# Kernel tuning notes

Measured on AMD Instinct MI355X. Metric: run time of the kernel, lower is better.

## Reference

```python
"""Hybrid chunk-causal streaming encoder: one inference step through DEPTH=4 layers.

Layers 0,2 (even): one combined input projection feeds two parallel head groups,
  A = chunked gMLP spatial gating (8 groups x 128 channels, 128-position blocks,
      chunk-causal lower-triangular W_s), and
  B = stick-breaking attention (16 heads x 64, strictly causal, no positions);
  their outputs are concatenated into one output projection.
Layers 1,3 (odd): RWKV-7 time mixing (32 heads x 64, per-token wkv recurrence,
  value residual from the first RWKV layer).
Every layer: x <- LN(alpha*x + mixer(x)); x <- LN(alpha*x + ConvFFN(x));
  x <- x + sigmoid(x @ Wg) * (p[i] @ Wp)   (per-layer input embedding).

Inputs: x_prompt (BATCH,SEQ,D_MODEL), x_sample (DEC_BATCH,DEC_SEQ,D_MODEL),
  cache_sb_k, cache_sb_v (N_EVEN,DEC_BATCH,PAST_LEN,B_HEADS,B_HEAD_DIM),
  state_rwkv_wkv (N_ODD,DEC_BATCH,C_HEADS,C_HEAD_DIM,C_HEAD_DIM) indexed [value,key],
  state_rwkv_shift (N_ODD,DEC_BATCH,D_MODEL), state_ffn_conv (DEPTH,DEC_BATCH,CONV_W-1,D_FF),
  p_prompt (DEPTH,BATCH,SEQ,PLE_DIM), p_sample (DEPTH,DEC_BATCH,DEC_SEQ,PLE_DIM), weights.
Returns (y_prompt (BATCH,SEQ,D_MODEL), y_sample (DEC_BATCH,DEC_SEQ,D_MODEL),
  new_sb_k_prompt, new_sb_v_prompt (N_EVEN,BATCH,SEQ,B_HEADS,B_HEAD_DIM),
  new_wkv_prompt (N_ODD,BATCH,C_HEADS,C_HEAD_DIM,C_HEAD_DIM), new_shift_prompt (N_ODD,BATCH,D_MODEL),
  new_conv_prompt (DEPTH,BATCH,CONV_W-1,D_FF),
  new_sb_k_sample, new_sb_v_sample (N_EVEN,DEC_BATCH,DEC_SEQ,B_HEADS,B_HEAD_DIM),
  new_gmlp_v_sample (N_EVEN,DEC_BATCH,DEC_SEQ,A_HEADS,A_DIM),
  new_wkv_sample (N_ODD,DEC_BATCH,C_HEADS,C_HEAD_DIM,C_HEAD_DIM), new_shift_sample (N_ODD,DEC_BATCH,D_MODEL),
  new_conv_sample (DEPTH,DEC_BATCH,CONV_W-1,D_FF)).
"""
import jax
import jax.numpy as jnp
from jax import lax

D_MODEL = 2048
BATCH = 1
SEQ = 8192
DEPTH = 4
DEC_BATCH = 16
DEC_SEQ = 64
PAST_LEN = 2048

CHUNK = 64
A_WIDTH = D_MODEL // 2
A_HEADS = 8
A_DIM = A_WIDTH // A_HEADS
A_BLOCK = 128
B_HEAD_DIM = 64
B_WIDTH = D_MODEL // 2
B_HEADS = B_WIDTH // B_HEAD_DIM
SB_QBLOCK = 128
EVEN_IN = 2 * A_WIDTH + 3 * B_WIDTH
EVEN_MIX = A_WIDTH + B_WIDTH
C_HEAD_DIM = 64
C_HEADS = D_MODEL // C_HEAD_DIM
C_DECAY_LORA = 96
C_ICLR_LORA = 96
C_VRES_LORA = 64
C_GATE_LORA = 256
C_GN_EPS = 64e-5
D_FF = ((8 * D_MODEL // 3 + 255) // 256) * 256
CONV_W = 3
PLE_DIM = 256
LN_EPS = 1e-5
DN_ALPHA = (2 * DEPTH) ** 0.25
DN_BETA = (8 * DEPTH) ** -0.25
N_EVEN = (DEPTH + 1) // 2
N_ODD = DEPTH // 2


def _layernorm(x, g, b, eps=LN_EPS):
    xf = x.astype(jnp.float32)
    mu = xf.mean(-1, keepdims=True)
    var = jnp.square(xf - mu).mean(-1, keepdims=True)
    return ((xf - mu) * lax.rsqrt(var + eps) * g + b).astype(x.dtype)


def _chunk_mask(n):
    i = jnp.arange(n)
    return (i[:, None] // CHUNK) >= (i[None, :] // CHUNK)


def _spatial_gate(u, vn, w_s, b_s):
    n = u.shape[2]
    w = jnp.where(_chunk_mask(n)[None], w_s[:, :n, :n], 0.0)
    mixed = jnp.einsum('hts,bnshc->bnthc', w, vn) + b_s[:, :n].T[None, None, :, :, None]
    return u * mixed


def _even_project(x, w_in, lnv_g, lnv_b):
    bsz, t, _ = x.shape
    h = x @ w_in
    z_a = jax.nn.gelu(h[..., :2 * A_WIDTH])
    u = z_a[..., :A_WIDTH]
    va = _layernorm(z_a[..., A_WIDTH:], lnv_g, lnv_b)
    o = 2 * A_WIDTH
    q = h[..., o:o + B_WIDTH].reshape(bsz, t, B_HEADS, B_HEAD_DIM)
    k = h[..., o + B_WIDTH:o + 2 * B_WIDTH].reshape(bsz, t, B_HEADS, B_HEAD_DIM)
    v = h[..., o + 2 * B_WIDTH:].reshape(bsz, t, B_HEADS, B_HEAD_DIM)
    return u, va, q, k, v


def _stick_breaking(q, k, v, q_pos):
    f32 = jnp.float32
    z = jnp.einsum('bqhd,bkhd->bhqk', q.astype(f32), k.astype(f32)) * (B_HEAD_DIM ** -0.5)
    k_pos = jnp.arange(k.shape[1])
    mask = k_pos[None, :] < q_pos[:, None]
    log_fail = jnp.where(mask, jax.nn.log_sigmoid(-z), 0.0)
    incl = lax.cumsum(log_fail, axis=3, reverse=True)
    after = jnp.concatenate([incl[..., 1:], jnp.zeros_like(incl[..., :1])], axis=-1)
    wts = jnp.where(mask, jnp.exp(jax.nn.log_sigmoid(z) + after), 0.0)
    return jnp.einsum('bhqk,bkhd->bqhd', wts, v.astype(f32)).astype(v.dtype)


def _stick_breaking_prompt(q, k, v):
    bsz, t, h, d = q.shape
    nb = t // SB_QBLOCK
    qb = q.reshape(bsz, nb, SB_QBLOCK, h, d).transpose(1, 0, 2, 3, 4)
    starts = jnp.arange(nb) * SB_QBLOCK

    def one_block(args):
        qi, s = args
        return _stick_breaking(qi, k, v, s + jnp.arange(SB_QBLOCK))

    out = lax.map(one_block, (qb, starts))
    return out.transpose(1, 0, 2, 3, 4).reshape(bsz, t, h, d)


def _even_mixer_prompt(x, w_in, lnv_g, lnv_b, w_s, b_s, w_o):
    bsz, t, _ = x.shape
    u, va, q, k, v = _even_project(x, w_in, lnv_g, lnv_b)
    nb = t // A_BLOCK
    blk = lambda a: a.reshape(bsz, nb, A_BLOCK, A_HEADS, A_DIM)
    a_out = _spatial_gate(blk(u), blk(va), w_s, b_s).reshape(bsz, t, A_WIDTH)
    b_out = _stick_breaking_prompt(q, k, v).reshape(bsz, t, B_WIDTH)
    out = jnp.concatenate([a_out, b_out], axis=-1) @ w_o
    return out, k, v


def _even_mixer_sample(x, k_cache, v_cache, w_in, lnv_g, lnv_b, w_s, b_s, w_o):
    bsz, t, _ = x.shape
    u, va, q, k, v = _even_project(x, w_in, lnv_g, lnv_b)
    blk = lambda a: a.reshape(bsz, 1, t, A_HEADS, A_DIM)
    a_out = _spatial_gate(blk(u), blk(va), w_s, b_s).reshape(bsz, t, A_WIDTH)
    past = k_cache.shape[1]
    k_all = jnp.concatenate([k_cache.astype(k.dtype), k], axis=1)
    v_all = jnp.concatenate([v_cache.astype(v.dtype), v], axis=1)
    b_out = _stick_breaking(q, k_all, v_all, past + jnp.arange(t)).reshape(bsz, t, B_WIDTH)
    out = jnp.concatenate([a_out, b_out], axis=-1) @ w_o
    return out, k, v, va.reshape(bsz, t, A_HEADS, A_DIM)


def _wkv7_scan(r, w, k, v, a, b, s0):
    f32 = jnp.float32

    def step(s, inp):
        r_t, w_t, k_t, v_t, a_t, b_t = inp
        sa = jnp.einsum('bhij,bhj->bhi', s, a_t)
        s = s * w_t[:, :, None, :] + sa[..., None] * b_t[:, :, None, :] + v_t[..., None] * k_t[:, :, None, :]
        return s, jnp.einsum('bhij,bhj->bhi', s, r_t)

    tm = lambda a_: jnp.moveaxis(a_.astype(f32), 1, 0)
    s_fin, y = lax.scan(step, s0.astype(f32), (tm(r), tm(w), tm(k), tm(v), tm(a), tm(b)))
    return jnp.moveaxis(y, 0, 1), s_fin


def _rwkv7(x, x_last, s0, v_first, vres, mu, w_r, w_k, w_v, w_o, w0, w1, w2,
           a0, a1, a2, g1, g2, k_k, k_a, r_k, gn_g, gn_b):
    bsz, t, d = x.shape
    f32 = jnp.float32
    x_prev = jnp.concatenate([x_last[:, None, :].astype(x.dtype), x[:, :-1]], axis=1)
    xx = x_prev - x
    xr, xw, xk, xv, xa, xg = (x + xx * mu[j] for j in range(6))
    r = xr @ w_r
    k = xk @ w_k
    v = xv @ w_v
    log_w = -jax.nn.softplus(-(w0 + jnp.tanh(xw @ w1) @ w2)) - 0.5
    if vres is None:
        v_first = v
    else:
        v0, v1, v2 = vres
        v = v + (v_first - v) * jax.nn.sigmoid(v0 + (xv @ v1) @ v2)
    a = jax.nn.sigmoid(a0 + (xa @ a1) @ a2)
    g = jax.nn.sigmoid(xg @ g1) @ g2
    hv = lambda z: z.astype(f32).reshape(bsz, t, C_HEADS, C_HEAD_DIM)
    kk = hv(k * k_k)
    kk = kk / jnp.maximum(jnp.sqrt(jnp.sum(kk * kk, axis=-1, keepdims=True)), 1e-12)
    k = k * (1 + (a - 1) * k_a)
    rh, kh, vh, ah = hv(r), hv(k), hv(v), hv(a)
    decay = jnp.exp(-jnp.exp(hv(log_w)))
    y, s_fin = _wkv7_scan(rh, decay, kh, vh, -kk, kk * ah, s0)
    mu_y = y.mean(-1, keepdims=True)
    var_y = jnp.square(y - mu_y).mean(-1, keepdims=True)
    y = ((y - mu_y) * lax.rsqrt(var_y + C_GN_EPS)).reshape(bsz, t, d) * gn_g + gn_b
    bonus = jnp.sum(rh * kh * r_k, axis=-1, keepdims=True) * vh
    y = y + bonus.reshape(bsz, t, d)
    out = (y * g).astype(x.dtype) @ w_o
    return out, s_fin, x[:, -1], v_first


def _conv_ffn(x, conv_prev, w_in, conv_w, conv_b, w_out):
    t = x.shape[1]
    h = x @ w_in
    hg, hu = h[..., :D_FF], h[..., D_FF:]
    hp = jnp.concatenate([conv_prev.astype(hg.dtype), hg], axis=1)
    hc = conv_b
    for j in range(CONV_W):
        hc = hc + hp[:, j:j + t] * conv_w[j]
    out = (jax.nn.gelu(hc) * hu) @ w_out
    return out, hp[:, t:]


def _trunk(x, p, W, sb_k_cache, sb_v_cache, wkv0, shift0, conv0):
    is_prompt = sb_k_cache is None
    new_k, new_v, new_va, new_wkv, new_shift, new_conv = [], [], [], [], [], []
    v_first = None
    for i in range(DEPTH):
        j = i // 2
        if i % 2 == 0:
            args = (W['even_w_in'][j], W['even_lnv_g'][j], W['even_lnv_b'][j],
                    W['even_w_s'][j], W['even_b_s'][j], W['even_w_o'][j])
            if is_prompt:
                mix, k, v = _even_mixer_prompt(x, *args)
            else:
                mix, k, v, va = _even_mixer_sample(x, sb_k_cache[j], sb_v_cache[j], *args)
                new_va.append(va)
            new_k.append(k)
            new_v.append(v)
        else:
            vres = None if j == 0 else (W['c_v0'][j - 1], W['c_v1'][j - 1], W['c_v2'][j - 1])
            mix, s_fin, last, v_first = _rwkv7(
                x, shift0[j], wkv0[j], v_first, vres, W['c_mu'][j], W['c_w_r'][j], W['c_w_k'][j],
                W['c_w_v'][j], W['c_w_o'][j], W['c_w0'][j], W['c_w1'][j], W['c_w2'][j],
                W['c_a0'][j], W['c_a1'][j], W['c_a2'][j], W['c_g1'][j], W['c_g2'][j],
                W['c_k_k'][j], W['c_k_a'][j], W['c_r_k'][j], W['c_gn_g'][j], W['c_gn_b'][j])
            new_wkv.append(s_fin)
            new_shift.append(last)
        x = _layernorm(DN_ALPHA * x + mix, W['ln1_g'][i], W['ln1_b'][i])
        f, conv_rows = _conv_ffn(x, conv0[i], W['ffn_w_in'][i], W['ffn_conv_w'][i],
                                 W['ffn_conv_b'][i], W['ffn_w_out'][i])
        new_conv.append(conv_rows)
        x = _layernorm(DN_ALPHA * x + f, W['ln2_g'][i], W['ln2_b'][i])
        x = x + jax.nn.sigmoid(x @ W['ple_gate'][i]) * (p[i] @ W['ple_proj'][i])
    st = lambda l: jnp.stack(l) if l else None
    return x, st(new_k), st(new_v), st(new_va), st(new_wkv), st(new_shift), st(new_conv)


def setup_inputs(seed: int = 0) -> dict:
    key = jax.random.key(seed)
    keys = jax.random.split(key, 64)
    ctr = [0]

    def nk():
        kk = keys[ctr[0]]
        ctr[0] += 1
        return kk

    def nrm(shape, scale=1.0):
        return jax.random.normal(nk(), shape, jnp.float32) * scale

    def gain(shape):
        return 1.0 + nrm(shape, 0.02)

    f = D_MODEL ** -0.5
    in_col_scale = jnp.concatenate([jnp.ones((2 * A_WIDTH + 2 * B_WIDTH,), jnp.float32),
                                    jnp.full((B_WIDTH,), DN_BETA, jnp.float32)])
    return {
        'x_prompt': nrm((BATCH, SEQ, D_MODEL)),
        'x_sample': nrm((DEC_BATCH, DEC_SEQ, D_MODEL)),
        'cache_sb_k': nrm((N_EVEN, DEC_BATCH, PAST_LEN, B_HEADS, B_HEAD_DIM)),
        'cache_sb_v': nrm((N_EVEN, DEC_BATCH, PAST_LEN, B_HEADS, B_HEAD_DIM), DN_BETA),
        'state_rwkv_wkv': nrm((N_ODD, DEC_BATCH, C_HEADS, C_HEAD_DIM, C_HEAD_DIM), 0.3),
        'state_rwkv_shift': nrm((N_ODD, DEC_BATCH, D_MODEL)),
        'state_ffn_conv': nrm((DEPTH, DEC_BATCH, CONV_W - 1, D_FF), DN_BETA),
        'p_prompt': nrm((DEPTH, BATCH, SEQ, PLE_DIM)),
        'p_sample': nrm((DEPTH, DEC_BATCH, DEC_SEQ, PLE_DIM)),
        'even_w_in': nrm((N_EVEN, D_MODEL, EVEN_IN), f) * in_col_scale,
        'even_lnv_g': gain((N_EVEN, A_WIDTH)),
        'even_lnv_b': nrm((N_EVEN, A_WIDTH), 0.02),
        'even_w_s': nrm((N_EVEN, A_HEADS, A_BLOCK, A_BLOCK), 0.5 * A_BLOCK ** -0.5),
        'even_b_s': gain((N_EVEN, A_HEADS, A_BLOCK)),
        'even_w_o': nrm((N_EVEN, EVEN_MIX, D_MODEL), DN_BETA * EVEN_MIX ** -0.5),
        'c_mu': jax.random.uniform(nk(), (N_ODD, 6, D_MODEL), jnp.float32),
        'c_w_r': nrm((N_ODD, D_MODEL, D_MODEL), f),
        'c_w_k': nrm((N_ODD, D_MODEL, D_MODEL), f),
        'c_w_v': nrm((N_ODD, D_MODEL, D_MODEL), f * DN_BETA),
        'c_w_o': nrm((N_ODD, D_MODEL, D_MODEL), f * DN_BETA),
        'c_w0': nrm((N_ODD, D_MODEL), 1.0),
        'c_w1': nrm((N_ODD, D_MODEL, C_DECAY_LORA), f),
        'c_w2': nrm((N_ODD, C_DECAY_LORA, D_MODEL), 0.5 * C_DECAY_LORA ** -0.5),
        'c_a0': nrm((N_ODD, D_MODEL), 0.5),
        'c_a1': nrm((N_ODD, D_MODEL, C_ICLR_LORA), f),
        'c_a2': nrm((N_ODD, C_ICLR_LORA, D_MODEL), 0.5 * C_ICLR_LORA ** -0.5),
        'c_v0': nrm((N_ODD - 1, D_MODEL), 0.5),
        'c_v1': nrm((N_ODD - 1, D_MODEL, C_VRES_LORA), f),
        'c_v2': nrm((N_ODD - 1, C_VRES_LORA, D_MODEL), 0.5 * C_VRES_LORA ** -0.5),
        'c_g1': nrm((N_ODD, D_MODEL, C_GATE_LORA), f),
        'c_g2': nrm((N_ODD, C_GATE_LORA, D_MODEL), C_GATE_LORA ** -0.5),
        'c_k_k': 0.85 + nrm((N_ODD, D_MODEL), 0.02),
        'c_k_a': gain((N_ODD, D_MODEL)),
        'c_r_k': nrm((N_ODD, C_HEADS, C_HEAD_DIM), 0.1),
        'c_gn_g': gain((N_ODD, D_MODEL)),
        'c_gn_b': nrm((N_ODD, D_MODEL), 0.02),
        'ffn_w_in': nrm((DEPTH, D_MODEL, 2 * D_FF), f * DN_BETA),
        'ffn_conv_w': nrm((DEPTH, CONV_W, D_FF), CONV_W ** -0.5),
        'ffn_conv_b': nrm((DEPTH, D_FF), 0.02),
        'ffn_w_out': nrm((DEPTH, D_FF, D_MODEL), DN_BETA * D_FF ** -0.5),
        'ln1_g': gain((DEPTH, D_MODEL)),
        'ln1_b': nrm((DEPTH, D_MODEL), 0.02),
        'ln2_g': gain((DEPTH, D_MODEL)),
        'ln2_b': nrm((DEPTH, D_MODEL), 0.02),
        'ple_proj': nrm((DEPTH, PLE_DIM, D_MODEL), PLE_DIM ** -0.5),
        'ple_gate': nrm((DEPTH, D_MODEL, D_MODEL), f),
    }


def reference(x_prompt, x_sample, cache_sb_k, cache_sb_v, state_rwkv_wkv, state_rwkv_shift,
              state_ffn_conv, p_prompt, p_sample, even_w_in, even_lnv_g, even_lnv_b, even_w_s,
              even_b_s, even_w_o, c_mu, c_w_r, c_w_k, c_w_v, c_w_o, c_w0, c_w1, c_w2, c_a0, c_a1,
              c_a2, c_v0, c_v1, c_v2, c_g1, c_g2, c_k_k, c_k_a, c_r_k, c_gn_g, c_gn_b, ffn_w_in,
              ffn_conv_w, ffn_conv_b, ffn_w_out, ln1_g, ln1_b, ln2_g, ln2_b, ple_proj, ple_gate):
    W = dict(even_w_in=even_w_in, even_lnv_g=even_lnv_g, even_lnv_b=even_lnv_b, even_w_s=even_w_s,
             even_b_s=even_b_s, even_w_o=even_w_o, c_mu=c_mu, c_w_r=c_w_r, c_w_k=c_w_k,
             c_w_v=c_w_v, c_w_o=c_w_o, c_w0=c_w0, c_w1=c_w1, c_w2=c_w2, c_a0=c_a0, c_a1=c_a1,
             c_a2=c_a2, c_v0=c_v0, c_v1=c_v1, c_v2=c_v2, c_g1=c_g1, c_g2=c_g2, c_k_k=c_k_k,
             c_k_a=c_k_a, c_r_k=c_r_k, c_gn_g=c_gn_g, c_gn_b=c_gn_b, ffn_w_in=ffn_w_in,
             ffn_conv_w=ffn_conv_w, ffn_conv_b=ffn_conv_b, ffn_w_out=ffn_w_out, ln1_g=ln1_g,
             ln1_b=ln1_b, ln2_g=ln2_g, ln2_b=ln2_b, ple_proj=ple_proj, ple_gate=ple_gate)
    bp = x_prompt.shape[0]
    wkv_zero = jnp.zeros((N_ODD, bp, C_HEADS, C_HEAD_DIM, C_HEAD_DIM), jnp.float32)
    shift_zero = jnp.zeros((N_ODD, bp, D_MODEL), x_prompt.dtype)
    conv_zero = jnp.zeros((DEPTH, bp, CONV_W - 1, D_FF), x_prompt.dtype)
    y_prompt, k_p, v_p, _, wkv_p, shift_p, conv_p = _trunk(
        x_prompt, p_prompt, W, None, None, wkv_zero, shift_zero, conv_zero)
    y_sample, k_s, v_s, va_s, wkv_s, shift_s, conv_s = _trunk(
        x_sample, p_sample, W, cache_sb_k, cache_sb_v, state_rwkv_wkv, state_rwkv_shift, state_ffn_conv)
    return (y_prompt, y_sample, k_p, v_p, wkv_p, shift_p, conv_p, k_s, v_s, va_s, wkv_s, shift_s, conv_s)
```

## Files before the change

kernel.hip:

```cpp
#include <hip/hip_runtime.h>
#include <cstdio>
#include <cstdint>

#ifndef MK_ONE_LAUNCH
#define MK_ONE_LAUNCH 1
#endif

namespace pg8 {
#define PG8_LAS __attribute__((address_space(3)))
typedef unsigned short bf16_t;
typedef short bf16x8 __attribute__((ext_vector_type(8)));
typedef float f32x4 __attribute__((ext_vector_type(4)));
typedef unsigned u32x4 __attribute__((ext_vector_type(4)));
typedef unsigned u32x2 __attribute__((ext_vector_type(2)));
constexpr int BM = 256, BK = 64, HALF = 128, HTB = HALF * BK * 2  , STAGE_BYTES = 8 * HTB, NXCD = 8, WGM = 8;

__host__ __device__ __forceinline__ int lds_byte(int r, int c) { const int st = (r >> 4) * 2 + (c >> 5), rr = r & 15, cc = c & 31, ob = rr * 64 + cc * 2; return st * 1024 + (ob ^ (((ob >> 9) & 1) << 5)); }
__host__ __device__ __forceinline__ void stage_rc(int b, int& R, int& C) { const int st = b / 1024, sb = b % 1024, swz = sb ^ (((sb >> 9) & 1) << 5); R = (st >> 1) * 16 + swz / 64; C = (st & 1) * 32 + (swz % 64) / 2; }
__host__ __device__ __forceinline__ int perm32(int rho) { const int n = rho >> 4, i = rho & 15; return 8 * (i >> 2) + 4 * n + (i & 3); }

struct Unit { int pm, pn, k0, nt, sp; };
struct Gemm { const bf16_t* A; const bf16_t* Bt; int M, N, K, lda; unsigned long long asel0, asel1; size_t asel_stride; };
__device__ __forceinline__ const char* a_base(const Gemm& g, const Unit& u) {
    size_t off = 0;
    if (g.asel_stride) { const unsigned sel = (unsigned)(((u.pn < 16) ? (g.asel0 >> (4 * u.pn)) : (g.asel1 >> (4 * (u.pn & 15)))) & 15ull); off = (size_t)sel * g.asel_stride; }
    return (const char*)(g.A + off) + (size_t)u.pm * ((size_t)BM * g.lda * 2) + (size_t)u.k0 * 2;
}

__host__ __device__ __forceinline__ void tile_of(int wgid, int nM, int nN, Unit& u) {
    const int nwg = nM * nN; { const int q = nwg / NXCD, r = nwg % NXCD, xcd = wgid % NXCD, off = wgid / NXCD; wgid = (xcd < r ? xcd * (q + 1) : r * (q + 1) + (xcd - r) * q) + off; }
    const int nig = WGM * nN, gid = wgid / nig, fm = gid * WGM, gsz = (nM - fm) < WGM ? (nM - fm) : WGM;
    u.pm = fm + ((wgid % nig) % gsz); u.pn = (wgid % nig) / gsz; u.k0 = 0; u.nt = -1; u.sp = 0;
}
struct StaticOrder {
    int nM, nN, nwg, G, c;
    __host__ __device__ void init(int M, int N, int G_, int c_) { nM = M / BM; nN = N / BM; nwg = nM * nN; G = G_; c = c_; }
    __host__ __device__ bool next(int i, Unit& u) const { const long L = (long)i * G + c; if (L >= nwg) return false; tile_of((int)L, nM, nN, u); return true; }
    __device__ __forceinline__ void a_ready(const Unit&) const {}
    __device__ __forceinline__ void done(const Unit&) const {}
};
struct SplitOrder {
    int G, c, nchunk;
    __host__ __device__ void init(int K, int G_, int c_) { G = G_; c = c_; nchunk = K / 128; }
    __host__ __device__ bool next(int i, Unit& u) const {
        const long L = (long)i * G + c;
        if (L < 256) { tile_of((int)L, 32, 8, u); return true; }
        const int v = (int)(L - 256); if (v >= 256) return false;
        const int tile = v & 31, s = v >> 5, c0 = (nchunk * s) >> 3, c1 = (nchunk * (s + 1)) >> 3;
        u.pm = 32 + (tile >> 3); u.pn = tile & 7; u.k0 = c0 * 128; u.nt = (c1 - c0) * 2; u.sp = s; return true;
    }
    __device__ __forceinline__ void a_ready(const Unit&) const {}
    __device__ __forceinline__ void done(const Unit&) const {}
};

__device__ __forceinline__ unsigned cvt_pk_bf16(float lo, float hi) { unsigned r; asm volatile("v_cvt_pk_bf16_f32 %0, %1, %2" : "=v"(r) : "v"(lo), "v"(hi)); return r; }

template <class Epi, class Sched, bool ALIGN_EPI = false>
__device__ __forceinline__ void gemm_phase(PG8_LAS unsigned char* lds, const Gemm g, const Sched& S, const Epi& E) {
    int tid_ = threadIdx.x; asm volatile("" : "+v"(tid_));
    const int tid = tid_, wid = __builtin_amdgcn_readfirstlane(tid >> 6), lane = tid & 63, wr = wid >> 2, wc = wid & 3, fr = lane & 15, fq = lane >> 4;
    const int K = g.K, nt = K / BK, lda = g.lda;
    unsigned voffA[2], voffB[2];
#pragma unroll
    for (int i = 0; i < 2; ++i) { int R, C; stage_rc(tid * 16 + i * 8192, R, C); const int Rb = Epi::PERM ? ((R & ~31) + perm32(R & 31)) : R;
        voffA[i] = (unsigned)(R * lda + C) * 2u; voffB[i] = (unsigned)(Rb * K + C) * 2u; }
    const size_t kstep = (size_t)(BK * 2);
    const size_t hstepA = (size_t)HALF * lda * 2, hstepB = (size_t)HALF * K * 2;
    const size_t tstepB = 2 * hstepB;
    const unsigned ldsw = (unsigned)wid * 1024u;
    const int aoff = lds_byte(wr * 64 + fr, fq * 8), boff = lds_byte(wc * 32 + fr, fq * 8);
#define PG8_SA(b, h) (((b) * 2 + (h)) * HTB)
#define PG8_SB(b, h) ((4 + (b) * 2 + (h)) * HTB)
#define PG8_STAGE(bufoff, gbase, voff) do { _Pragma("unroll") for (int _i = 0; _i < 2; ++_i) \
        __builtin_amdgcn_global_load_lds((const unsigned*)((const char*)(gbase) + (voff)[_i]), (PG8_LAS unsigned*)(lds + (bufoff) + ldsw + _i * 8192), 16, 0, 0); } while (0)
#define PG8_LDA(dst, b, h) do { _Pragma("unroll") for (int m = 0; m < 4; ++m) _Pragma("unroll") for (int k = 0; k < 2; ++k) dst[m][k] = *(const PG8_LAS bf16x8*)(lds + PG8_SA(b, h) + aoff + m * 2048 + k * 1024); } while (0)
#define PG8_LDB(dst, b, h) do { _Pragma("unroll") for (int n = 0; n < 2; ++n) _Pragma("unroll") for (int k = 0; k < 2; ++k) dst[n][k] = *(const PG8_LAS bf16x8*)(lds + PG8_SB(b, h) + boff + n * 2048 + k * 1024); } while (0)
#define PG8_MMA(ai, bj, At, Bt) do { __builtin_amdgcn_s_setprio(1); _Pragma("unroll") for (int m = 0; m < 4; ++m) _Pragma("unroll") for (int n = 0; n < 2; ++n) _Pragma("unroll") for (int k = 0; k < 2; ++k) \
        acc[ai][bj][m][n] = __builtin_amdgcn_mfma_f32_16x16x32_bf16(Bt[n][k], At[m][k], acc[ai][bj][m][n], 0, 0, 0); __builtin_amdgcn_s_setprio(0); } while (0)
#define PG8_WAIT_V(n) asm volatile("s_waitcnt vmcnt(" #n ")" ::: "memory")
#define PG8_WAIT_L(n) asm volatile("s_waitcnt lgkmcnt(" #n ")" ::: "memory")
#define PG8_BAR __builtin_amdgcn_s_barrier()
#define PG8_SCHED __builtin_amdgcn_sched_barrier(0)
    Unit cur, nxt; int ui = 0;
    if (!S.next(0, cur)) return;
    f32x4 acc[2][2][4][2];
#pragma unroll
    for (int a = 0; a < 2; ++a)
#pragma unroll
        for (int b = 0; b < 2; ++b)
#pragma unroll
            for (int m = 0; m < 4; ++m)
#pragma unroll
                for (int n = 0; n < 2; ++n) acc[a][b][m][n] = (f32x4){0.f, 0.f, 0.f, 0.f};
    bf16x8 At[4][2], B0[2][2], B1[2][2];
    const char* cA = a_base(g, cur); const char* cB = (const char*)g.Bt + (size_t)cur.pn * tstepB + (size_t)cur.k0 * 2;
    S.a_ready(cur);
    PG8_STAGE(PG8_SB(0, 0), cB, voffB); PG8_STAGE(PG8_SB(0, 1), cB + hstepB, voffB); PG8_STAGE(PG8_SA(0, 0), cA, voffA); PG8_STAGE(PG8_SA(0, 1), cA + hstepA, voffA);
    if (wr == 1) PG8_BAR;
    PG8_WAIT_V(2); PG8_BAR;
    PG8_STAGE(PG8_SB(1, 0), cB + kstep, voffB); PG8_STAGE(PG8_SA(1, 0), cA + kstep, voffA); PG8_STAGE(PG8_SB(1, 1), cB + hstepB + kstep, voffB);
    PG8_WAIT_V(6); PG8_BAR;
    for (;;) {
        const bool has_next = S.next(ui + 1, nxt);
        const char* nA = has_next ? a_base(g, nxt) : cA; const char* nB = has_next ? (const char*)g.Bt + (size_t)nxt.pn * tstepB + (size_t)nxt.k0 * 2 : cB;
        const int unt = cur.nt < 0 ? nt : cur.nt;
#pragma unroll 1
        for (int t = 0; t < unt; t += 2) {
            const bool last = (t == unt - 2);
            const char* a1 = cA + (size_t)(t + 1) * kstep;
            const char* a2 = last ? nA : cA + (size_t)(t + 2) * kstep; const char* b2 = last ? nB : cB + (size_t)(t + 2) * kstep;
            const char* a3 = a2 + kstep; const char* b3 = b2 + kstep;
            if (last && has_next) S.a_ready(nxt);
            PG8_LDB(B0, 0, 0); PG8_LDB(B1, 0, 1); PG8_SCHED; PG8_LDA(At, 0, 0); PG8_STAGE(PG8_SA(1, 1), a1 + hstepA, voffA);
            PG8_WAIT_V(8); PG8_WAIT_L(0); PG8_BAR; PG8_MMA(0, 0, At, B0); PG8_MMA(0, 1, At, B1); PG8_BAR; PG8_SCHED;
            PG8_LDA(At, 0, 1); PG8_STAGE(PG8_SB(0, 0), b2, voffB); PG8_STAGE(PG8_SB(0, 1), b2 + hstepB, voffB); PG8_STAGE(PG8_SA(0, 0), a2, voffA);
            PG8_WAIT_V(8); PG8_WAIT_L(0); PG8_BAR; PG8_MMA(1, 0, At, B0); PG8_MMA(1, 1, At, B1); PG8_BAR; PG8_SCHED;
            PG8_LDB(B0, 1, 0); PG8_LDB(B1, 1, 1); PG8_SCHED; PG8_LDA(At, 1, 0); PG8_STAGE(PG8_SA(0, 1), a2 + hstepA, voffA);
            PG8_WAIT_V(8); PG8_WAIT_L(0); PG8_BAR; PG8_MMA(0, 0, At, B0); PG8_MMA(0, 1, At, B1); PG8_BAR; PG8_SCHED;
            PG8_LDA(At, 1, 1); PG8_STAGE(PG8_SB(1, 0), b3, voffB); PG8_STAGE(PG8_SB(1, 1), b3 + hstepB, voffB); PG8_STAGE(PG8_SA(1, 0), a3, voffA);
            PG8_WAIT_V(8); PG8_WAIT_L(0); PG8_BAR; PG8_MMA(1, 0, At, B0); PG8_MMA(1, 1, At, B1); PG8_BAR; PG8_SCHED;
        }
        if constexpr (ALIGN_EPI) { if (wr == 0) PG8_BAR; }
        E(acc, cur, wr, wc, fr, fq); S.done(cur);
        if (!has_next) break;
#pragma unroll
        for (int a = 0; a < 2; ++a)
#pragma unroll
            for (int b = 0; b < 2; ++b)
#pragma unroll
                for (int m = 0; m < 4; ++m)
#pragma unroll
                    for (int n = 0; n < 2; ++n) acc[a][b][m][n] = (f32x4){0.f, 0.f, 0.f, 0.f};
        cur = nxt; cA = nA; cB = nB; ++ui;
        if constexpr (ALIGN_EPI) { if (wr == 1) PG8_BAR; }
    }
    PG8_WAIT_V(0);
    if constexpr (!ALIGN_EPI) { if (wr == 0) PG8_BAR; }
    PG8_BAR;
#undef PG8_SA
#undef PG8_SB
#undef PG8_STAGE
#undef PG8_LDA
#undef PG8_LDB
#undef PG8_MMA
#undef PG8_WAIT_V
#undef PG8_WAIT_L
#undef PG8_BAR
#undef PG8_SCHED
}
}

constexpr int NWAVES = 8, NTHREADS = 512;
constexpr int D = 2048, MP = 8192, MS = 1024, M = MP + MS;
constexpr int AW = 1024, EVEN_IN = 5120, DFF = 5632, PLE = 256;
constexpr int N_O1 = 7168, N_O2 = 8192;
constexpr float ALPHA = 1.6817928305074292f;
constexpr float LN_EPS = 1e-5f, GN_EPS = 64e-5f;
constexpr float SB_THRESH = 100.0f;

constexpr size_t OFF_YP = 0, OFF_YS = 16777216, OFF_KP = 18874368, OFF_VP = 35651584, OFF_WKVP = 52428800, OFF_SHP = 52690944, OFF_CVP = 52695040,
                 OFF_KS = 52740096, OFF_VS = 54837248, OFF_VAS = 56934400, OFF_WKVS = 59031552, OFF_SHS = 63225856, OFF_CVS = 63291392, OUT_END = 64012288;

enum { I_XP = 0, I_XS, I_CK, I_CV, I_WKV, I_SHIFT, I_CONV, I_PP, I_PS, I_EWIN, I_LNVG, I_LNVB, I_EWS, I_EBS, I_EWO, I_MU, I_CWR, I_CWK, I_CWV, I_CWO, I_W0, I_W1, I_W2,
       I_A0, I_A1, I_A2, I_V0, I_V1, I_V2, I_G1, I_G2, I_KK, I_KA, I_RK, I_GNG, I_GNB, I_FWIN, I_FCW, I_FCB, I_FWOUT, I_LN1G, I_LN1B, I_LN2G, I_LN2B, I_PLEP, I_PLEG, N_IN };

constexpr size_t MiB = 1u << 20;
constexpr size_t WS_CTL = 0, CTL_ZERO_BYTES = 1 * MiB;
constexpr size_t SZ_WIN = 5120ull * 2048 * 2, SZ_W22 = 2048ull * 2048 * 2, SZ_W1T = 7168ull * 2048 * 2, SZ_W2T = 8192ull * 256 * 2, SZ_FIN = 11264ull * 2048 * 2, SZ_FOUT = 2048ull * 5632 * 2, SZ_WP = 2048ull * 256 * 2;
constexpr size_t WS_WIN = 1 * MiB, WS_WOE = WS_WIN + 2 * SZ_WIN, WS_W1T = WS_WOE + 2 * SZ_W22, WS_W2T = WS_W1T + 2 * SZ_W1T, WS_WOC = WS_W2T + 2 * SZ_W2T,
                 WS_FIN = WS_WOC + 2 * SZ_W22, WS_FOUT = WS_FIN + 4 * SZ_FIN, WS_WG = WS_FOUT + 4 * SZ_FOUT, WS_WP = WS_WG + 4 * SZ_W22, WS_WEND = WS_WP + 4 * SZ_WP;
constexpr size_t SZ_X32 = (size_t)M * D * 4, SZ_X16 = (size_t)M * D * 2, SZ_PB = (size_t)M * PLE * 2, SZ_H16 = (size_t)M * 1024 * 2, SZ_FF16 = (size_t)M * DFF * 2, SZ_H1 = (size_t)M * 512 * 2;
constexpr size_t WS_X = WS_WEND, WS_XB = WS_X + SZ_X32, WS_Y = WS_XB + 2 * SZ_X16,
                 WS_PB = WS_Y + SZ_X32, WS_V1 = WS_PB + 4 * SZ_PB, WS_SCR = WS_V1 + SZ_X32;
constexpr size_t WS_U = WS_SCR, WS_ZV = WS_U + SZ_H16, WS_QF = WS_ZV + SZ_H16, WS_AO = WS_QF + 2 * SZ_H16, WS_EVEN_END = WS_AO + SZ_X16;
constexpr size_t WS_MIX = WS_SCR, WS_R = WS_MIX + 6 * SZ_X16, WS_K = WS_R + SZ_X32, WS_V3 = WS_K + SZ_X32, WS_H1 = WS_V3 + SZ_X32, WS_WD = WS_H1 + SZ_H1, WS_AA = WS_WD + SZ_X32,
                 WS_VG = WS_AA + SZ_X16, WS_GG = WS_VG + SZ_X16, WS_ODD_END = WS_GG + SZ_X16, WS_YS = WS_MIX, WS_YG = WS_MIX + SZ_X32;
constexpr size_t SZ_SLAB = (size_t)MS * D * 4, WS_SLAB = WS_ODD_END;
constexpr size_t WS_HG = WS_SCR, WS_HU = WS_HG + SZ_FF16, WS_ACT = WS_HU + SZ_FF16, WS_PPF = WS_ACT + SZ_FF16, WS_FFN_END = WS_PPF + SZ_X32;
constexpr size_t WS_END = WS_SLAB + 7 * SZ_SLAB;
static_assert(WS_FFN_END <= WS_SLAB && WS_EVEN_END <= WS_SLAB, "overlays below the slabs");
static_assert(WS_END <= 1568358400ull, "workspace map exceeds the guaranteed d_ws size");
constexpr int CW_BAR = 4096;

constexpr int LDS_BYTES = 147456;
constexpr int LDSCTL_OFF = LDS_BYTES - 256;

#define GAS __attribute__((address_space(1)))
#define LAS __attribute__((address_space(3)))
typedef unsigned short bf16;
typedef unsigned v4u __attribute__((ext_vector_type(4)));
typedef unsigned v2u __attribute__((ext_vector_type(2)));
typedef float f32x4 __attribute__((ext_vector_type(4)));
typedef float f32x2 __attribute__((ext_vector_type(2)));
#define LDS_WAIT() asm volatile("s_waitcnt lgkmcnt(0)" ::: "memory")
#define VM_WAIT() asm volatile("s_waitcnt vmcnt(0)" ::: "memory")
using pg8::cvt_pk_bf16;
__device__ __forceinline__ float bf_lo(unsigned w) { return __uint_as_float(w << 16); }
__device__ __forceinline__ float bf_hi(unsigned w) { return __uint_as_float(w & 0xffff0000u); }
__device__ __forceinline__ float sigmoid_f(float x) { return 1.f / (1.f + __expf(-x)); }
__device__ __forceinline__ float tanh_f(float x) { return 1.f - 2.f / (1.f + __expf(2.f * x)); }
__device__ __forceinline__ float gelu_f(float x) { const float u = 0.7978845608028654f * (x + 0.044715f * x * x * x); return x / (1.f + __expf(-2.f * u)); }
__device__ __forceinline__ f32x4 gelu4(f32x4 v) { return (f32x4){gelu_f(v.x), gelu_f(v.y), gelu_f(v.z), gelu_f(v.w)}; }
__device__ __forceinline__ v2u pk4(f32x4 v) { v2u r; r.x = cvt_pk_bf16(v.x, v.y); r.y = cvt_pk_bf16(v.z, v.w); return r; }
__device__ __forceinline__ float fma_s(float a, float b, float c) { float r; asm("v_fma_f32 %0, %1, %2, %3" : "=v"(r) : "v"(a), "v"(b), "v"(c)); return r; }
__device__ __forceinline__ float mul_s(float a, float b) { float r; asm("v_mul_f32_e32 %0, %1, %2" : "=v"(r) : "v"(a), "v"(b)); return r; }
template <int CTRL> __device__ __forceinline__ float dpp_f(float x) { return __builtin_bit_cast(float, __builtin_amdgcn_update_dpp(0, __builtin_bit_cast(int, x), CTRL, 0xF, 0xF, true)); }
__device__ __forceinline__ float reduce8(float x) { x += dpp_f<0xB1>(x); x += dpp_f<0x4E>(x); x += dpp_f<0x141>(x); return x; }
__device__ __forceinline__ float reduce16(float x) { x = reduce8(x); x += dpp_f<0x140>(x); return x; }
__device__ __forceinline__ float wave_sum(float x) { x = reduce16(x); x += __shfl_xor(x, 16); x += __shfl_xor(x, 32); return x; }

#define XLAS LAS
#define XB_TMO      128
#define XB_XCNT(j)  (256  + 64 * (j))
#define XB_XSUB(j)  (1280 + 64 * (j))
#define XB_XGEN(j)  (2304 + 64 * (j))
#define XB_TOP      3328
#define XB_TOPGEN   3392
#define XCD_BAR_WORDS 3456
#define XB_SPIN_CAP (1u << 18)
__device__ __forceinline__ unsigned xb_ld(unsigned* p)              { return __hip_atomic_load(p, __ATOMIC_RELAXED, __HIP_MEMORY_SCOPE_AGENT); }
__device__ __forceinline__ unsigned xb_add(unsigned* p, unsigned v) { return __hip_atomic_fetch_add(p, v, __ATOMIC_RELAXED, __HIP_MEMORY_SCOPE_AGENT); }
__device__ __forceinline__ unsigned xb_xcc_id() { return (unsigned)__builtin_amdgcn_s_getreg((3 << 11) | 20) & 0xFu; }
#define XB_SPIN(cond, bar) do { unsigned _sp = 0; while (cond) { __builtin_amdgcn_s_sleep(1); \
    if ((++_sp & 255u) == 0u) { if (xb_ld(&(bar)[XB_TMO])) break; if (_sp > XB_SPIN_CAP) { atomicAdd(&(bar)[XB_TMO], 1u); break; } } } } while (0)
struct XcdBarrier { unsigned* bar; unsigned x; volatile LAS unsigned* st; };
__device__ __forceinline__ XcdBarrier xcd_barrier_post(unsigned* bar, volatile LAS unsigned* st) {
    XcdBarrier b; b.bar = bar; b.x = xb_xcc_id(); b.st = st;
    if (threadIdx.x == 0) (void)xb_add(&bar[XB_XCNT(b.x)], 1u);
    return b;
}
__device__ __forceinline__ void xcd_barrier_complete(unsigned* bar, unsigned x, unsigned& nloc, unsigned& nx) {
    const unsigned G = gridDim.x * gridDim.y * gridDim.z;
    unsigned sum, cnt, mine, sp = 0u;
    for (;;) {
        sum = 0u; cnt = 0u; mine = 0u;
#pragma unroll
        for (unsigned j = 0; j < 16; ++j) { const unsigned c = xb_ld(&bar[XB_XCNT(j)]); sum += c; cnt += (c > 0u) ? 1u : 0u; mine = (j == x) ? c : mine; }
        if (sum == G) break;
        __builtin_amdgcn_s_sleep(1);
        if ((++sp & 255u) == 0u) { if (xb_ld(&bar[XB_TMO])) break; if (sp > XB_SPIN_CAP) { atomicAdd(&bar[XB_TMO], 1u); break; } }
    }
    nloc = mine > 0u ? mine : 1u; nx = cnt > 0u ? cnt : 1u;
}
__device__ __forceinline__ void xcd_barrier(const XcdBarrier& b) {
    asm volatile("s_waitcnt vmcnt(0)" ::: "memory");
    __syncthreads();
    if (threadIdx.x == 0) {
        unsigned* bar = b.bar;
        __builtin_amdgcn_s_waitcnt(0);
        unsigned nloc = b.st[0], nx = b.st[1];
        if (nloc == 0u) { xcd_barrier_complete(bar, b.x, nloc, nx); b.st[0] = nloc; b.st[1] = nx; }
        const unsigned old = xb_add(&bar[XB_XSUB(b.x)], 1u);
        const unsigned gen = old / nloc;
        if (old + 1u == (gen + 1u) * nloc) {
            __builtin_amdgcn_fence(__ATOMIC_RELEASE, "agent");
            asm volatile("s_waitcnt vmcnt(0)" ::: "memory");
            const unsigned og = xb_add(&bar[XB_TOP], 1u);
            const unsigned tg = og / nx;
            if (og + 1u == (tg + 1u) * nx) xb_add(&bar[XB_TOPGEN], 1u);
            else XB_SPIN(xb_ld(&bar[XB_TOPGEN]) == tg, bar);
            __builtin_amdgcn_fence(__ATOMIC_ACQUIRE, "agent");
            xb_add(&bar[XB_XGEN(b.x)], 1u);
            asm volatile("s_waitcnt vmcnt(0)" ::: "memory");
        } else {
            XB_SPIN(xb_ld(&bar[XB_XGEN(b.x)]) == gen, bar);
            __builtin_amdgcn_fence(__ATOMIC_ACQUIRE, "agent");
            asm volatile("s_waitcnt vmcnt(0)" ::: "memory");
        }
    }
    __syncthreads();
}

struct Args { const float* in[N_IN]; float* out; unsigned char* ws; int ph_lo, ph_hi; };

__device__ __forceinline__ const float* inp(const Args& a, int i) { int k = i; asm volatile("" : "+s"(k)); return a.in[k]; }
__device__ __forceinline__ unsigned char* wsp(const Args& a) { size_t z = 0; asm volatile("" : "+s"(z)); return a.ws + z; }
__device__ __forceinline__ float* outp(const Args& a) { size_t z = 0; asm volatile("" : "+s"(z)); return a.out + z; }

__device__ __forceinline__ bool seq_start(int m) { return m == 0 || (m >= MP && ((m - MP) & 63) == 0); }

template <class F> __device__ __forceinline__ void epi_each(const f32x4 (&acc)[2][2][4][2], const pg8::Unit& u, int wr, int wc, int fr, int fq, F&& f) {
#pragma unroll
    for (int ai = 0; ai < 2; ++ai)
#pragma unroll
        for (int m = 0; m < 4; ++m) { const int row = u.pm * 256 + ai * 128 + wr * 64 + m * 16 + fr;
#pragma unroll
            for (int bj = 0; bj < 2; ++bj)
#pragma unroll
                for (int n = 0; n < 2; ++n) f(row, u.pn * 256 + bj * 128 + wc * 32 + n * 16 + fq * 4, acc[ai][bj][m][n]);
            asm volatile("" ::: "memory"); }
}
template <class F> __device__ __forceinline__ void epi_each8(const f32x4 (&acc)[2][2][4][2], const pg8::Unit& u, int wr, int wc, int fr, int fq, F&& f) {
#pragma unroll
    for (int ai = 0; ai < 2; ++ai)
#pragma unroll
        for (int m = 0; m < 4; ++m) { const int row = u.pm * 256 + ai * 128 + wr * 64 + m * 16 + fr;
#pragma unroll
            for (int bj = 0; bj < 2; ++bj) f(row, u.pn * 256 + bj * 128 + wc * 32 + fq * 8, acc[ai][bj][m][0], acc[ai][bj][m][1]);
            asm volatile("" ::: "memory"); }
}

struct EpiEvenIn {
    static constexpr bool PERM = false;
    bf16* U; bf16* ZV; float* QF; float* out; int j;
    __device__ __forceinline__ void operator()(const f32x4 (&acc)[2][2][4][2], const pg8::Unit& u, int wr, int wc, int fr, int fq) const {
        const int grp = u.pn >> 2;
        if (grp == 0) epi_each(acc, u, wr, wc, fr, fq, [&](int row, int col, f32x4 v) { *(v2u*)(U + (size_t)row * 1024 + col) = pk4(gelu4(v)); });
        else if (grp == 1) epi_each(acc, u, wr, wc, fr, fq, [&](int row, int col, f32x4 v) { *(v2u*)(ZV + (size_t)row * 1024 + (col - 1024)) = pk4(gelu4(v)); });
        else if (grp == 2) epi_each(acc, u, wr, wc, fr, fq, [&](int row, int col, f32x4 v) { *(f32x4*)(QF + (size_t)row * 1024 + (col - 2048)) = v; });
        else { float* bp = out + (grp == 3 ? OFF_KP : OFF_VP) + (size_t)j * MP * 1024; float* bs = out + (grp == 3 ? OFF_KS : OFF_VS) + (size_t)j * MS * 1024; const int c0 = grp == 3 ? 3072 : 4096;
            epi_each(acc, u, wr, wc, fr, fq, [&](int row, int col, f32x4 v) { float* d = row < MP ? bp + (size_t)row * 1024 : bs + (size_t)(row - MP) * 1024; *(f32x4*)(d + (col - c0)) = v; }); }
    }
};
struct EpiResid {
    static constexpr bool PERM = false;
    const float* X; float* Y; float* SL;
    __device__ __forceinline__ void operator()(const f32x4 (&acc)[2][2][4][2], const pg8::Unit& u, int wr, int wc, int fr, int fq) const {
        if (u.sp == 0) epi_each(acc, u, wr, wc, fr, fq, [&](int row, int col, f32x4 v) { const size_t o = (size_t)row * D + col; const f32x4 x = *(const f32x4*)(X + o); *(f32x4*)(Y + o) = x * ALPHA + v; });
        else { float* sl = SL + (size_t)(u.sp - 1) * MS * D; epi_each(acc, u, wr, wc, fr, fq, [&](int row, int col, f32x4 v) { *(f32x4*)(sl + (size_t)(row - MP) * D + col) = v; }); }
    }
};
struct EpiFfnIn {
    static constexpr bool PERM = true;
    bf16* HG; bf16* HU; float* out; int layer;
    __device__ __forceinline__ void operator()(const f32x4 (&acc)[2][2][4][2], const pg8::Unit& u, int wr, int wc, int fr, int fq) const {
        if (u.pn < 22) { float* cp = out + OFF_CVP + (size_t)layer * 2 * DFF; float* cs = out + OFF_CVS + (size_t)layer * 16 * 2 * DFF;
            epi_each8(acc, u, wr, wc, fr, fq, [&](int row, int col, f32x4 v0, f32x4 v1) {
                v4u w; w.x = cvt_pk_bf16(v0.x, v0.y); w.y = cvt_pk_bf16(v0.z, v0.w); w.z = cvt_pk_bf16(v1.x, v1.y); w.w = cvt_pk_bf16(v1.z, v1.w);
                *(v4u*)(HG + (size_t)row * DFF + col) = w;
                float* d = nullptr;
                if (row < MP) { if (row >= MP - 2) d = cp + (size_t)(row - (MP - 2)) * DFF; }
                else { const int t = (row - MP) & 63, b = (row - MP) >> 6; if (t >= 62) d = cs + ((size_t)b * 2 + (t - 62)) * DFF; }
                if (d) { *(f32x4*)(d + col) = v0; *(f32x4*)(d + col + 4) = v1; } }); }
        else epi_each8(acc, u, wr, wc, fr, fq, [&](int row, int col, f32x4 v0, f32x4 v1) {
                v4u w; w.x = cvt_pk_bf16(v0.x, v0.y); w.y = cvt_pk_bf16(v0.z, v0.w); w.z = cvt_pk_bf16(v1.x, v1.y); w.w = cvt_pk_bf16(v1.z, v1.w);
                *(v4u*)(HU + (size_t)row * DFF + (col - DFF)) = w; });
    }
};
struct EpiF32 {
    static constexpr bool PERM = false;
    float* C; int ldc;
    __device__ __forceinline__ void operator()(const f32x4 (&acc)[2][2][4][2], const pg8::Unit& u, int wr, int wc, int fr, int fq) const {
        epi_each(acc, u, wr, wc, fr, fq, [&](int row, int col, f32x4 v) { *(f32x4*)(C + (size_t)row * ldc + col) = v; });
    }
};
struct EpiPle {
    static constexpr bool PERM = false;
    float* X; bf16* XB; const float* PPF; float* yout;
    __device__ __forceinline__ void operator()(const f32x4 (&acc)[2][2][4][2], const pg8::Unit& u, int wr, int wc, int fr, int fq) const {
        epi_each(acc, u, wr, wc, fr, fq, [&](int row, int col, f32x4 v) { const size_t o = (size_t)row * D + col; const f32x4 x = *(const f32x4*)(X + o), pp = *(const f32x4*)(PPF + o);
            f32x4 r; r.x = x.x + sigmoid_f(v.x) * pp.x; r.y = x.y + sigmoid_f(v.y) * pp.y; r.z = x.z + sigmoid_f(v.z) * pp.z; r.w = x.w + sigmoid_f(v.w) * pp.w;
            *(f32x4*)(X + o) = r; *(v2u*)(XB + o) = pk4(r); if (yout) *(f32x4*)(yout + o) = r; });
    }
};
struct EpiO1 {
    static constexpr bool PERM = false;
    float* R; float* K; float* V; bf16* H1;
    __device__ __forceinline__ void operator()(const f32x4 (&acc)[2][2][4][2], const pg8::Unit& u, int wr, int wc, int fr, int fq) const {
        const int pn = u.pn;
        if (pn < 8) epi_each(acc, u, wr, wc, fr, fq, [&](int row, int col, f32x4 v) { *(f32x4*)(R + (size_t)row * D + col) = v; });
        else if (pn < 16) epi_each(acc, u, wr, wc, fr, fq, [&](int row, int col, f32x4 v) { *(f32x4*)(K + (size_t)row * D + (col - 2048)) = v; });
        else if (pn < 24) epi_each(acc, u, wr, wc, fr, fq, [&](int row, int col, f32x4 v) { *(f32x4*)(V + (size_t)row * D + (col - 4096)) = v; });
        else {
            const int t = pn - 24; const int lim = t == 3 ? 256 : (t == 2 ? 64 : 96), off = t == 3 ? 256 : 96 * t; const bool ident = (t == 1 || t == 2); const float c1 = t == 0 ? -2.f : -1.f, m = t == 0 ? 2.f : 1.f, ad = t == 0 ? -1.f : 0.f;
            epi_each(acc, u, wr, wc, fr, fq, [&](int row, int col, f32x4 v) { const int lc = col - pn * 256; if (lc < lim) { f32x4 o = v;
                if (!ident) { o.x = m / (1.f + __expf(c1 * v.x)) + ad; o.y = m / (1.f + __expf(c1 * v.y)) + ad; o.z = m / (1.f + __expf(c1 * v.z)) + ad; o.w = m / (1.f + __expf(c1 * v.w)) + ad; }
                *(v2u*)(H1 + (size_t)row * 512 + off + lc) = pk4(o); } }); }
    }
};
struct EpiO2 {
    static constexpr bool PERM = false;
    float* WD; bf16* AA; bf16* VG; bf16* GG; const float* w0; const float* a0; const float* v0;
    __device__ __forceinline__ void operator()(const f32x4 (&acc)[2][2][4][2], const pg8::Unit& u, int wr, int wc, int fr, int fq) const {
        const int grp = u.pn >> 3;
        if (grp == 0) epi_each(acc, u, wr, wc, fr, fq, [&](int row, int col, f32x4 v) { const f32x4 b = *(const f32x4*)(w0 + col); f32x4 r;
            r.x = __expf(-0.6065306597126334f * sigmoid_f(b.x + v.x)); r.y = __expf(-0.6065306597126334f * sigmoid_f(b.y + v.y)); r.z = __expf(-0.6065306597126334f * sigmoid_f(b.z + v.z)); r.w = __expf(-0.6065306597126334f * sigmoid_f(b.w + v.w));
            *(f32x4*)(WD + (size_t)row * D + col) = r; });
        else if (grp == 1) epi_each(acc, u, wr, wc, fr, fq, [&](int row, int col, f32x4 v) { const int c = col - 2048; const f32x4 b = *(const f32x4*)(a0 + c);
            f32x4 r = (f32x4){sigmoid_f(b.x + v.x), sigmoid_f(b.y + v.y), sigmoid_f(b.z + v.z), sigmoid_f(b.w + v.w)}; *(v2u*)(AA + (size_t)row * D + c) = pk4(r); });
        else if (grp == 2) { if (v0) epi_each(acc, u, wr, wc, fr, fq, [&](int row, int col, f32x4 v) { const int c = col - 4096; const f32x4 b = *(const f32x4*)(v0 + c);
            f32x4 r = (f32x4){sigmoid_f(b.x + v.x), sigmoid_f(b.y + v.y), sigmoid_f(b.z + v.z), sigmoid_f(b.w + v.w)}; *(v2u*)(VG + (size_t)row * D + c) = pk4(r); }); }
        else epi_each(acc, u, wr, wc, fr, fq, [&](int row, int col, f32x4 v) { const int c = col - 6144; *(v2u*)(GG + (size_t)row * D + c) = pk4(v); });
    }
};

struct Ctx { int tid, lane, wave, gw, NGW, gtid, NT; LAS unsigned char* lds; };
__device__ __forceinline__ Ctx make_ctx(LAS unsigned char* lds) { Ctx c; int t = threadIdx.x; asm volatile("" : "+v"(t)); c.tid = t; c.lane = t & 63; c.wave = __builtin_amdgcn_readfirstlane(t >> 6); c.lds = lds;
    c.gw = blockIdx.x * NWAVES + c.wave; c.NGW = gridDim.x * NWAVES; c.gtid = blockIdx.x * NTHREADS + t; c.NT = gridDim.x * NTHREADS; return c; }

struct TJD { int src_idx; unsigned long long src_off, dst_off; int K, N, row_off; };
#define TJ_ODD(j)  {I_EWIN, (unsigned long long)(j) * 2048 * 5120, WS_WIN + (j) * SZ_WIN, 2048, 5120, 0}, {I_EWO, (unsigned long long)(j) * 2048 * 2048, WS_WOE + (j) * SZ_W22, 2048, 2048, 0}, \
    {I_CWR, (unsigned long long)(j) * 2048 * 2048, WS_W1T + (j) * SZ_W1T, 2048, 2048, 0}, {I_CWK, (unsigned long long)(j) * 2048 * 2048, WS_W1T + (j) * SZ_W1T, 2048, 2048, 2048}, {I_CWV, (unsigned long long)(j) * 2048 * 2048, WS_W1T + (j) * SZ_W1T, 2048, 2048, 4096}, \
    {I_W1, (unsigned long long)(j) * 2048 * 96, WS_W1T + (j) * SZ_W1T, 2048, 96, 6144}, {I_A1, (unsigned long long)(j) * 2048 * 96, WS_W1T + (j) * SZ_W1T, 2048, 96, 6400}, {I_G1, (unsigned long long)(j) * 2048 * 256, WS_W1T + (j) * SZ_W1T, 2048, 256, 6912}, \
    {I_CWO, (unsigned long long)(j) * 2048 * 2048, WS_WOC + (j) * SZ_W22, 2048, 2048, 0}
#define TJ_FFN(i)  {I_FWIN, (unsigned long long)(i) * 2048 * 11264, WS_FIN + (i) * SZ_FIN, 2048, 11264, 0}, {I_FWOUT, (unsigned long long)(i) * 5632 * 2048, WS_FOUT + (i) * SZ_FOUT, 5632, 2048, 0}, \
    {I_PLEG, (unsigned long long)(i) * 2048 * 2048, WS_WG + (i) * SZ_W22, 2048, 2048, 0}, {I_PLEP, (unsigned long long)(i) * 256 * 2048, WS_WP + (i) * SZ_WP, 256, 2048, 0}
__device__ const TJD tj_table[35] = { TJ_ODD(0), TJ_ODD(1), {I_V1, 0ull, WS_W1T + 1 * SZ_W1T, 2048, 64, 6656}, TJ_FFN(0), TJ_FFN(1), TJ_FFN(2), TJ_FFN(3) };
constexpr int N_TJOBS = 35;
__device__ __forceinline__ void transpose_item(const float* W, int K, int N, bf16* WT, int row_off, LAS float* scr, int item, int lane) {
    const int nblk = N / 32, kb = item / nblk, nb = item % nblk, k0 = 64 * kb, n0 = 32 * nb;
#pragma unroll 8
    for (int i = 0; i < 32; ++i) { const int kk = 2 * i + (lane >> 5); scr[kk * 33 + (lane & 31)] = W[(size_t)(k0 + kk) * N + n0 + (lane & 31)]; }
    LDS_WAIT(); asm volatile("" ::: "memory");
    const int c = lane & 7;
#pragma unroll
    for (int j = 0; j < 4; ++j) { const int n = (lane >> 3) + 8 * j; const LAS float* s = scr + (8 * c) * 33 + n;
        v4u o; o.x = cvt_pk_bf16(s[0 * 33], s[1 * 33]); o.y = cvt_pk_bf16(s[2 * 33], s[3 * 33]); o.z = cvt_pk_bf16(s[4 * 33], s[5 * 33]); o.w = cvt_pk_bf16(s[6 * 33], s[7 * 33]);
        *(v4u*)(WT + (size_t)(row_off + n0 + n) * K + k0 + 8 * c) = o; }
    LDS_WAIT(); asm volatile("" ::: "memory");
}
__device__ __forceinline__ void p0_prologue(const Args& a, const Ctx& c) {
    LAS float* scr = (LAS float*)(c.lds + c.wave * 16384);
    for (int job = 0; job < N_TJOBS; ++job) { const TJD t = tj_table[job]; const int nit = (t.K / 64) * (t.N / 32); const float* src = a.in[t.src_idx] + t.src_off; bf16* dst = (bf16*)(wsp(a) + t.dst_off);
        for (int it = c.gw; it < nit; it += c.NGW) transpose_item(src, t.K, t.N, dst, t.row_off, scr, it, c.lane); }
    const float* pw2 = inp(a, I_W2); const float* pa2 = inp(a, I_A2); const float* pv2 = inp(a, I_V2); const float* pg2 = inp(a, I_G2);
    for (int idx = c.gtid; idx < 2 * 8192 * 32; idx += c.NT) { const int j = idx / (8192 * 32), r = idx % (8192 * 32), k8 = r / 8192, n = r % 8192, k0 = k8 * 8;
        float v[8];
#pragma unroll
        for (int e = 0; e < 8; ++e) { const int k = k0 + e; float x = 0.f;
            if (n < 2048) { if (k < 96) x = pw2[((size_t)j * 96 + k) * 2048 + n]; }
            else if (n < 4096) { if (k >= 96 && k < 192) x = pa2[((size_t)j * 96 + (k - 96)) * 2048 + (n - 2048)]; }
            else if (n < 6144) { if (j == 1 && k >= 192) x = pv2[(size_t)(k - 192) * 2048 + (n - 4096)]; }
            else x = pg2[((size_t)j * 256 + k) * 2048 + (n - 6144)];
            v[e] = x; }
        v4u o; o.x = cvt_pk_bf16(v[0], v[1]); o.y = cvt_pk_bf16(v[2], v[3]); o.z = cvt_pk_bf16(v[4], v[5]); o.w = cvt_pk_bf16(v[6], v[7]);
        *(v4u*)((bf16*)(wsp(a) + WS_W2T + j * SZ_W2T) + (size_t)n * 256 + k0) = o; }
    float* X = (float*)(wsp(a) + WS_X); bf16* XB = (bf16*)(wsp(a) + WS_XB);
    const float* pxp = inp(a, I_XP); const float* pxs = inp(a, I_XS);
    for (int m = c.gw; m < M; m += c.NGW) { const float* src = m < MP ? pxp + (size_t)m * D : pxs + (size_t)(m - MP) * D;
#pragma unroll
        for (int q = 0; q < 8; ++q) { const int col = (c.lane + 64 * q) * 4; const f32x4 v = *(const f32x4*)(src + col); *(f32x4*)(X + (size_t)m * D + col) = v; *(v2u*)(XB + (size_t)m * D + col) = pk4(v); } }
    bf16* PB = (bf16*)(wsp(a) + WS_PB);
    const float* ppp = inp(a, I_PP); const float* pps = inp(a, I_PS);
    for (int idx = c.gtid; idx < 4 * M * 32; idx += c.NT) { const int i = idx / (M * 32), r = idx % (M * 32), m = r / 32, c8 = (r % 32) * 8;
        const float* src = m < MP ? ppp + ((size_t)i * MP + m) * PLE + c8 : pps + ((size_t)i * MS + (m - MP)) * PLE + c8;
        const f32x4 v0 = *(const f32x4*)src, v1 = *(const f32x4*)(src + 4);
        v4u o; o.x = cvt_pk_bf16(v0.x, v0.y); o.y = cvt_pk_bf16(v0.z, v0.w); o.z = cvt_pk_bf16(v1.x, v1.y); o.w = cvt_pk_bf16(v1.z, v1.w);
        *(v4u*)(PB + ((size_t)i * M + m) * PLE + c8) = o; }
}

__device__ __forceinline__ void ln_phase(const float* Y, const float* SL, const float* g, const float* b, float* X, bf16* XB, const Ctx& c) {
    for (int m = c.gw; m < M; m += c.NGW) {
        const f32x4* yr = (const f32x4*)(Y + (size_t)m * D) + c.lane; f32x4 v[8]; float s = 0.f;
#pragma unroll
        for (int q = 0; q < 8; ++q) v[q] = yr[64 * q];
        if (m >= MP) {
#pragma unroll 1
            for (int sp = 0; sp < 7; ++sp) { const f32x4* pr = (const f32x4*)(SL + ((size_t)sp * MS + (m - MP)) * D) + c.lane;
#pragma unroll
                for (int q = 0; q < 8; ++q) v[q] += pr[64 * q]; } }
#pragma unroll
        for (int q = 0; q < 8; ++q) s += (v[q].x + v[q].y) + (v[q].z + v[q].w);
        const float mean = wave_sum(s) * (1.f / D); float s2 = 0.f;
#pragma unroll
        for (int q = 0; q < 8; ++q) { v[q] = v[q] - mean; s2 += (v[q].x * v[q].x + v[q].y * v[q].y) + (v[q].z * v[q].z + v[q].w * v[q].w); }
        const float rstd = 1.f / sqrtf(wave_sum(s2) * (1.f / D) + LN_EPS);
#pragma unroll
        for (int q = 0; q < 8; ++q) { const int col = (c.lane + 64 * q) * 4; const f32x4 g4 = *(const f32x4*)(g + col), b4 = *(const f32x4*)(b + col); const f32x4 o = v[q] * rstd * g4 + b4;
            *(f32x4*)(X + (size_t)m * D + col) = o; *(v2u*)(XB + (size_t)m * D + col) = pk4(o); }
    }
}

__device__ __forceinline__ void mix_phase(const Args& a, int j, const Ctx& c) {
    const float* X = (const float*)(wsp(a) + WS_X); bf16* MIX = (bf16*)(wsp(a) + WS_MIX); const float* mu = inp(a, I_MU) + (size_t)j * 6 * D; const float* shin = inp(a, I_SHIFT);
    for (int m = c.gw; m < M; m += c.NGW) {
        const float* xr = X + (size_t)m * D; const float* xp = xr - D; bool zero_prev = false;
        if (seq_start(m)) { if (m == 0) zero_prev = true; else xp = shin + ((size_t)j * 16 + ((m - MP) >> 6)) * D; }
        float* sh = nullptr;
        if (m == MP - 1) sh = outp(a) + OFF_SHP + (size_t)j * D; else if (m >= MP && ((m - MP) & 63) == 63) sh = outp(a) + OFF_SHS + ((size_t)j * 16 + ((m - MP) >> 6)) * D;
#pragma unroll
        for (int q = 0; q < 8; ++q) { const int col = (c.lane + 64 * q) * 4; const f32x4 x = *(const f32x4*)(xr + col); f32x4 p = (f32x4){0.f, 0.f, 0.f, 0.f}; if (!zero_prev) p = *(const f32x4*)(xp + col);
            const f32x4 dx = p - x;
#pragma unroll
            for (int s = 0; s < 6; ++s) { const f32x4 mu4 = *(const f32x4*)(mu + s * D + col); *(v2u*)(MIX + ((size_t)s * M + m) * D + col) = pk4(x + dx * mu4); }
            if (sh) *(f32x4*)(sh + col) = x; }
    }
}

__device__ __forceinline__ void unpack8(v4u w, float (&f)[8]) { f[0] = bf_lo(w.x); f[1] = bf_hi(w.x); f[2] = bf_lo(w.y); f[3] = bf_hi(w.y); f[4] = bf_lo(w.z); f[5] = bf_hi(w.z); f[6] = bf_lo(w.w); f[7] = bf_hi(w.w); }
__device__ __forceinline__ void load8f(const float* p, float (&f)[8]) { const f32x4 a = *(const f32x4*)p, b = *(const f32x4*)(p + 4); f[0] = a.x; f[1] = a.y; f[2] = a.z; f[3] = a.w; f[4] = b.x; f[5] = b.y; f[6] = b.z; f[7] = b.w; }
__device__ __forceinline__ void act_phase(const Args& a, int layer, const Ctx& c) {
    const bf16* HG = (const bf16*)(wsp(a) + WS_HG); const bf16* HU = (const bf16*)(wsp(a) + WS_HU); bf16* ACT = (bf16*)(wsp(a) + WS_ACT);
    const float* cw = inp(a, I_FCW) + (size_t)layer * 3 * DFF; const float* cb = inp(a, I_FCB) + (size_t)layer * DFF; const float* cst = inp(a, I_CONV);
    constexpr int C8 = DFF / 8;
    for (int idx = c.gtid; idx < M * C8; idx += c.NT) { const int row = idx / C8, col = (idx % C8) * 8;
        const int t = row < MP ? row : ((row - MP) & 63); const float* cprev = row < MP ? nullptr : cst + (((size_t)layer * 16 + ((row - MP) >> 6)) * 2) * DFF;
        float h2[8], h1[8], h0[8], hu[8], w0[8], w1[8], w2[8], bb[8];
        unpack8(*(const v4u*)(HG + (size_t)row * DFF + col), h2); unpack8(*(const v4u*)(HU + (size_t)row * DFF + col), hu);
        if (t >= 1) unpack8(*(const v4u*)(HG + (size_t)(row - 1) * DFF + col), h1);
        else if (cprev) load8f(cprev + DFF + col, h1);
        else {
#pragma unroll
            for (int e = 0; e < 8; ++e) h1[e] = 0.f; }
        if (t >= 2) unpack8(*(const v4u*)(HG + (size_t)(row - 2) * DFF + col), h0);
        else if (cprev) load8f(cprev + (t == 1 ? DFF : 0) + col, h0);
        else {
#pragma unroll
            for (int e = 0; e < 8; ++e) h0[e] = 0.f; }
        load8f(cw + col, w0); load8f(cw + DFF + col, w1); load8f(cw + 2 * DFF + col, w2); load8f(cb + col, bb);
        float o[8];
#pragma unroll
        for (int e = 0; e < 8; ++e) { const float hc = bb[e] + h0[e] * w0[e] + h1[e] * w1[e] + h2[e] * w2[e]; o[e] = gelu_f(hc) * hu[e]; }
        v4u w; w.x = cvt_pk_bf16(o[0], o[1]); w.y = cvt_pk_bf16(o[2], o[3]); w.z = cvt_pk_bf16(o[4], o[5]); w.w = cvt_pk_bf16(o[6], o[7]);
        *(v4u*)(ACT + (size_t)row * DFF + col) = w; }
}

__device__ __forceinline__ void spatial_task(const Args& a, int j, int row0, int n, int h, const Ctx& c) {
    LAS float* vn = (LAS float*)c.lds;
    LAS float* Wl = vn + 128 * 128;
    LAS float* st = Wl + 128 * 132;
    const bf16* ZV = (const bf16*)(wsp(a) + WS_ZV); const bf16* U = (const bf16*)(wsp(a) + WS_U); bf16* AO = (bf16*)(wsp(a) + WS_AO);
    const float* lg = inp(a, I_LNVG) + (size_t)j * AW; const float* lb = inp(a, I_LNVB) + (size_t)j * AW;
    const float* Wg = inp(a, I_EWS) + ((size_t)j * 8 + h) * 128 * 128; const float* bs = inp(a, I_EBS) + ((size_t)j * 8 + h) * 128;
    for (int rr = 0; rr < 16; ++rr) { const int r = c.wave * 16 + rr; if (r < n) {
        const v4u* zr = (const v4u*)(ZV + (size_t)(row0 + r) * AW) + c.lane * 2; float f[16]; { float t8[8]; unpack8(zr[0], t8);
#pragma unroll
            for (int e = 0; e < 8; ++e) f[e] = t8[e]; unpack8(zr[1], t8);
#pragma unroll
            for (int e = 0; e < 8; ++e) f[8 + e] = t8[e]; }
        float s = 0.f;
#pragma unroll
        for (int e = 0; e < 16; ++e) s += f[e];
        const float mean = wave_sum(s) * (1.f / AW); float s2 = 0.f;
#pragma unroll
        for (int e = 0; e < 16; ++e) { const float d = f[e] - mean; s2 += d * d; }
        const float rstd = 1.f / sqrtf(wave_sum(s2) * (1.f / AW) + LN_EPS);
        if (c.lane == 0) { st[r * 2] = mean; st[r * 2 + 1] = rstd; } } }
    for (int k = 0; k < 32; ++k) { const int idx = c.tid + k * NTHREADS, t = idx >> 7, s = idx & 127; Wl[t * 132 + s] = Wg[idx]; }
    __syncthreads();
    float* vaout = (row0 >= MP) ? outp(a) + OFF_VAS + (size_t)j * MS * AW + (size_t)(row0 - MP) * AW + h * 128 : nullptr;
    for (int k = 0; k < 32; ++k) { const int idx = c.tid + k * NTHREADS, s = idx >> 7, cc = idx & 127;
        if (s < n) { const float z = __uint_as_float((unsigned)ZV[(size_t)(row0 + s) * AW + h * 128 + cc] << 16);
            const float v = (z - st[s * 2]) * st[s * 2 + 1] * lg[h * 128 + cc] + lb[h * 128 + cc]; vn[s * 128 + cc] = v; if (vaout) vaout[(size_t)s * AW + cc] = v; } }
    __syncthreads();
    const int t = c.tid >> 2, cq = c.tid & 3;
    if (t < n) { const int s_end = (t < 64) ? 64 : n;
        f32x4 acc[8];
#pragma unroll
        for (int e = 0; e < 8; ++e) acc[e] = (f32x4){0.f, 0.f, 0.f, 0.f};
        for (int s = 0; s < s_end; s += 4) { const f32x4 w4 = *(const LAS f32x4*)(Wl + t * 132 + s);
#pragma unroll
            for (int q = 0; q < 4; ++q) { const float w = w4[q]; const LAS f32x4* vr = (const LAS f32x4*)(vn + (s + q) * 128 + cq * 32);
#pragma unroll
                for (int e = 0; e < 8; ++e) acc[e] += vr[e] * w; } }
        const float bias = bs[t]; const size_t row = (size_t)(row0 + t);
        const v4u* up = (const v4u*)(U + row * AW + h * 128 + cq * 32); v4u* op = (v4u*)(AO + row * D + h * 128 + cq * 32);
#pragma unroll
        for (int e2 = 0; e2 < 4; ++e2) { float uf[8]; unpack8(up[e2], uf); const f32x4 a0 = acc[2 * e2] + bias, a1 = acc[2 * e2 + 1] + bias;
            v4u w; w.x = cvt_pk_bf16(uf[0] * a0.x, uf[1] * a0.y); w.y = cvt_pk_bf16(uf[2] * a0.z, uf[3] * a0.w); w.z = cvt_pk_bf16(uf[4] * a1.x, uf[5] * a1.y); w.w = cvt_pk_bf16(uf[6] * a1.z, uf[7] * a1.w); op[e2] = w; } }
    __syncthreads();
}

typedef float f32x16 __attribute__((ext_vector_type(16)));
typedef short s16x8 __attribute__((ext_vector_type(8)));
typedef short s16x4 __attribute__((ext_vector_type(4)));
__device__ __forceinline__ unsigned cvtpk(float lo, float hi) { typedef float f2_t __attribute__((ext_vector_type(2))); typedef __bf16 b2_t __attribute__((ext_vector_type(2))); f2_t v = {lo, hi}; b2_t b = __builtin_convertvector(v, b2_t); return __builtin_bit_cast(unsigned, b); }
__device__ __forceinline__ s16x8 pack8(float x0, float x1, float x2, float x3, float x4, float x5, float x6, float x7) { v4u w; w.x = cvtpk(x0, x1); w.y = cvtpk(x2, x3); w.z = cvtpk(x4, x5); w.w = cvtpk(x6, x7); return __builtin_bit_cast(s16x8, w); }
__device__ __forceinline__ s16x4 tr_read(const LAS unsigned char* p) { typedef short v4i16_t __attribute__((ext_vector_type(4))); return __builtin_bit_cast(s16x4, __builtin_amdgcn_ds_read_tr16_b64_v4i16((LAS v4i16_t*)p)); }
constexpr int AT_KP = 144, AT_VP = 192, AT_WAVE_LDS = 32 * AT_KP + 32 * AT_VP;
__device__ __forceinline__ void attn_wave_task(const Args& a, int j, int task, const Ctx& c) {
    LAS unsigned char* kl = c.lds + c.wave * AT_WAVE_LDS; LAS unsigned char* vl = kl + 32 * AT_KP;
    const float* QF = (const float*)(wsp(a) + WS_QF); bf16* AO = (bf16*)(wsp(a) + WS_AO);
    int h, row0, pos0, b = 0; const bool smp = task >= 2048;
    if (!smp) { h = task & 15; const int qb = task >> 4; row0 = qb * 64; pos0 = row0; } else { const int s = task - 2048; h = s & 15; b = s >> 4; row0 = MP + b * 64; pos0 = 2048; }
    const int lane = c.lane, r32 = lane & 31, hi = lane >> 5;
    s16x8 qf[2][4];
#pragma unroll
    for (int qt = 0; qt < 2; ++qt)
#pragma unroll
        for (int s = 0; s < 4; ++s) { const float* qp = QF + (size_t)(row0 + qt * 32 + r32) * 1024 + h * 64 + 16 * s + 8 * hi; const f32x4 x0 = *(const f32x4*)qp * 0.125f, x1 = *(const f32x4*)(qp + 4) * 0.125f;
            qf[qt][s] = pack8(x0.x, x0.y, x0.z, x0.w, x1.x, x1.y, x1.z, x1.w); }
    f32x16 o[2][2];
#pragma unroll
    for (int qt = 0; qt < 2; ++qt)
#pragma unroll
        for (int dt = 0; dt < 2; ++dt)
#pragma unroll
            for (int r = 0; r < 16; ++r) o[qt][dt][r] = 0.f;
    float R0 = 0.f, R1 = 0.f;
    const float* kp_new = smp ? outp(a) + OFF_KS + (size_t)j * MS * 1024 + (size_t)(b * 64) * 1024 + h * 64 : outp(a) + OFF_KP + (size_t)j * MP * 1024 + h * 64;
    const float* vp_new = smp ? outp(a) + OFF_VS + (size_t)j * MS * 1024 + (size_t)(b * 64) * 1024 + h * 64 : outp(a) + OFF_VP + (size_t)j * MP * 1024 + h * 64;
    const float* kp_old = inp(a, I_CK) + ((size_t)j * 16 + b) * 2048 * 1024 + h * 64; const float* vp_old = inp(a, I_CV) + ((size_t)j * 16 + b) * 2048 * 1024 + h * 64;
    const LAS unsigned char* vtr = vl + (4 * hi + ((lane & 15) >> 2)) * AT_VP + (16 * ((lane >> 4) & 1) + 4 * (lane & 3)) * 2;
    const LAS unsigned char* kfr = kl + r32 * AT_KP + 16 * hi;
    for (int jt = (pos0 + 64) / 32 - 1; jt >= 0; --jt) {
        const int kpos0 = jt * 32;
        const float* ksrc; const float* vsrc;
        if (smp && kpos0 < 2048) { ksrc = kp_old + (size_t)kpos0 * 1024; vsrc = vp_old + (size_t)kpos0 * 1024; }
        else { const int r = kpos0 - (smp ? 2048 : 0); ksrc = kp_new + (size_t)r * 1024; vsrc = vp_new + (size_t)r * 1024; }
#pragma unroll
        for (int k = 0; k < 8; ++k) { const int e = lane + 64 * k, key = e >> 4, d4 = e & 15;
            *(LAS v2u*)(kl + key * AT_KP + d4 * 8) = pk4(*(const f32x4*)(ksrc + (size_t)key * 1024 + d4 * 4));
            *(LAS v2u*)(vl + key * AT_VP + d4 * 8) = pk4(*(const f32x4*)(vsrc + (size_t)key * 1024 + d4 * 4)); }
        LDS_WAIT(); asm volatile("" ::: "memory");
        f32x16 st0, st1;
#pragma unroll
        for (int r = 0; r < 16; ++r) { st0[r] = 0.f; st1[r] = 0.f; }
#pragma unroll
        for (int s = 0; s < 4; ++s) { const s16x8 kf = *(const LAS s16x8*)(kfr + 32 * s);
            st0 = __builtin_amdgcn_mfma_f32_32x32x16_bf16(kf, qf[0][s], st0, 0, 0, 0); st1 = __builtin_amdgcn_mfma_f32_32x32x16_bf16(kf, qf[1][s], st1, 0, 0, 0); }
#pragma unroll
        for (int qt = 0; qt < 2; ++qt) {
            const int ipos = pos0 + qt * 32 + r32; const float Rc = qt ? R1 : R0;
            float lf[16], ls[16];
#pragma unroll
            for (int r = 0; r < 16; ++r) { const float z = qt ? st1[r] : st0[r]; const bool valid = (kpos0 + (r & 3) + 8 * (r >> 2) + 4 * hi) < ipos;
                const float sp = fmaxf(z, 0.f) + __logf(1.f + __expf(-fabsf(z)));
                lf[r] = valid ? -sp : 0.f; ls[r] = valid ? z - sp : -1e30f; }
            float Gs[4], GP[4];
#pragma unroll
            for (int g = 0; g < 4; ++g) { Gs[g] = (lf[4 * g] + lf[4 * g + 1]) + (lf[4 * g + 2] + lf[4 * g + 3]);
                const auto rr = __builtin_amdgcn_permlane32_swap(__float_as_uint(Gs[g]), __float_as_uint(Gs[g]), false, false); GP[g] = __uint_as_float(hi ? rr[0] : rr[1]); }
            const float T2 = Gs[3], T1 = T2 + Gs[2], T0 = T1 + Gs[1];
            const float P3 = GP[3], P2 = P3 + GP[2], P1 = P2 + GP[1], P0 = P1 + GP[0];
            float later[4]; later[3] = hi ? 0.f : P3; later[2] = T2 + (hi ? P3 : P2); later[1] = T1 + (hi ? P2 : P1); later[0] = T0 + (hi ? P1 : P0);
            float w[16];
#pragma unroll
            for (int g = 0; g < 4; ++g) { const float A3 = Rc + later[g], A2 = A3 + lf[4 * g + 3], A1 = A2 + lf[4 * g + 2], A0 = A1 + lf[4 * g + 1];
                w[4 * g + 3] = __expf(ls[4 * g + 3] + A3); w[4 * g + 2] = __expf(ls[4 * g + 2] + A2); w[4 * g + 1] = __expf(ls[4 * g + 1] + A1); w[4 * g] = __expf(ls[4 * g] + A0); }
            const float Rn = Rc + ((T0 + Gs[0]) + P0);
            if (qt) R1 = Rn; else R0 = Rn;
            const s16x8 pf0 = pack8(w[0], w[1], w[2], w[3], w[4], w[5], w[6], w[7]), pf1 = pack8(w[8], w[9], w[10], w[11], w[12], w[13], w[14], w[15]);
#pragma unroll
            for (int dt = 0; dt < 2; ++dt) {
                const s16x4 v00 = tr_read(vtr + dt * 64), v01 = tr_read(vtr + dt * 64 + 8 * AT_VP), v10 = tr_read(vtr + dt * 64 + 16 * AT_VP), v11 = tr_read(vtr + dt * 64 + 24 * AT_VP);
                const s16x8 vf0 = (s16x8){v00[0], v00[1], v00[2], v00[3], v01[0], v01[1], v01[2], v01[3]}, vf1 = (s16x8){v10[0], v10[1], v10[2], v10[3], v11[0], v11[1], v11[2], v11[3]};
                o[qt][dt] = __builtin_amdgcn_mfma_f32_32x32x16_bf16(pf0, vf0, o[qt][dt], 0, 0, 0);
                o[qt][dt] = __builtin_amdgcn_mfma_f32_32x32x16_bf16(pf1, vf1, o[qt][dt], 0, 0, 0); }
        }
        LDS_WAIT(); asm volatile("" ::: "memory");
        if (__all(R0 < -SB_THRESH && R1 < -SB_THRESH)) break;
    }
#pragma unroll
    for (int qt = 0; qt < 2; ++qt)
#pragma unroll
        for (int dt = 0; dt < 2; ++dt)
#pragma unroll
            for (int r = 0; r < 16; ++r) { const int q = qt * 32 + (r & 3) + 8 * (r >> 2) + 4 * hi;
                AO[(size_t)(row0 + q) * D + 1024 + h * 64 + dt * 32 + r32] = (bf16)(cvtpk(o[qt][dt][r], 0.f) & 0xffffu); }
}
__device__ __forceinline__ void even_mix_phase(const Args& a, int j, const Ctx& c) {
    for (int task = blockIdx.x; task < 928; task += gridDim.x) {
        if (task < 512) spatial_task(a, j, (task >> 3) * 128, 128, task & 7, c);
        else if (task < 640) spatial_task(a, j, MP + ((task - 512) >> 3) * 64, 64, task & 7, c);
        else attn_wave_task(a, j, (task - 640) * 8 + c.wave, c);
    }
}

constexpr int SC_T = 32;
constexpr int SC_BUF = (5 * SC_T * 64 + 2 * SC_T * 16) * 4;
__device__ __forceinline__ void scan_load_chunk(const Args& a, int j, bool first, int row_base, int h, int rg, LAS float* buf, int lt) {
    const int s = lt >> 3, sub = lt & 7, c0 = sub * 8; const size_t off = (size_t)(row_base + s) * D + h * 64 + c0; const int ch = h * 64 + c0;
    float r[8], k[8], v[8], w[8], aa[8], kkp[8], kap[8];
    load8f((const float*)(wsp(a) + WS_R) + off, r); load8f((const float*)(wsp(a) + WS_K) + off, k); load8f((const float*)(wsp(a) + (first ? WS_V1 : WS_V3)) + off, v); load8f((const float*)(wsp(a) + WS_WD) + off, w);
    unpack8(*(const v4u*)((const bf16*)(wsp(a) + WS_AA) + off), aa);
    load8f(inp(a, I_KK) + (size_t)j * D + ch, kkp); load8f(inp(a, I_KA) + (size_t)j * D + ch, kap);
    if (!first) { float vf[8], vg[8]; load8f((const float*)(wsp(a) + WS_V1) + off, vf); unpack8(*(const v4u*)((const bf16*)(wsp(a) + WS_VG) + off), vg);
#pragma unroll
        for (int e = 0; e < 8; ++e) v[e] = v[e] + (vf[e] - v[e]) * vg[e]; }
    float kk[8], ss = 0.f;
#pragma unroll
    for (int e = 0; e < 8; ++e) { kk[e] = k[e] * kkp[e]; ss += kk[e] * kk[e]; }
    ss = reduce8(ss);
    const float inv = 1.f / fmaxf(sqrtf(ss), 1e-12f);
    LAS float* pr = buf + s * 64 + c0; LAS float* pw = pr + SC_T * 64; LAS float* pk = pw + SC_T * 64; LAS float* pa = pk + SC_T * 64; LAS float* pb = pa + SC_T * 64;
    float o_k[8], o_a[8], o_b[8];
#pragma unroll
    for (int e = 0; e < 8; ++e) { const float kn = kk[e] * inv; o_k[e] = k[e] * (1.f + (aa[e] - 1.f) * kap[e]); o_a[e] = -kn; o_b[e] = kn * aa[e]; }
#pragma unroll
    for (int q = 0; q < 2; ++q) { *(LAS f32x4*)(pr + 4 * q) = (f32x4){r[4 * q], r[4 * q + 1], r[4 * q + 2], r[4 * q + 3]}; *(LAS f32x4*)(pw + 4 * q) = (f32x4){w[4 * q], w[4 * q + 1], w[4 * q + 2], w[4 * q + 3]};
        *(LAS f32x4*)(pk + 4 * q) = (f32x4){o_k[4 * q], o_k[4 * q + 1], o_k[4 * q + 2], o_k[4 * q + 3]}; *(LAS f32x4*)(pa + 4 * q) = (f32x4){o_a[4 * q], o_a[4 * q + 1], o_a[4 * q + 2], o_a[4 * q + 3]};
        *(LAS f32x4*)(pb + 4 * q) = (f32x4){o_b[4 * q], o_b[4 * q + 1], o_b[4 * q + 2], o_b[4 * q + 3]}; }
    if ((sub >> 1) == rg) { LAS float* pv = buf + 5 * SC_T * 64 + s * 16 + (sub & 1) * 8;
        *(LAS f32x4*)pv = (f32x4){v[0], v[1], v[2], v[3]}; *(LAS f32x4*)(pv + 4) = (f32x4){v[4], v[5], v[6], v[7]}; }
}
__device__ __forceinline__ void scan_store_y(const Args& a, int row_base, int h, int rg, const LAS float* buf, int lt) {
    const LAS float* yb = buf + 5 * SC_T * 64 + SC_T * 16; float* YS = (float*)(wsp(a) + WS_YS);
#pragma unroll
    for (int k = 0; k < 2; ++k) { const int idx = lt + 256 * k, s = idx >> 4, i = idx & 15; YS[(size_t)(row_base + s) * D + h * 64 + rg * 16 + i] = yb[s * 16 + i]; }
}
__device__ __forceinline__ void scan_phase(const Args& a, int j, const Ctx& c) {
    const bool first = (j == 0); const int G = gridDim.x, bid = blockIdx.x;
    constexpr int NPT = 128, NST = 2048;
    for (int it = 0;; ++it) {
        int task;
        if (G > NPT) { if (bid < NPT) { if (it > 0) break; task = bid; } else { task = NPT + (bid - NPT) + it * (G - NPT); if (task >= NPT + NST) break; } }
        else { task = bid + it * G; if (task >= NPT + NST) break; }
        int h, rg, row0, T; const float* s0 = nullptr; float* sout;
        if (task < NPT) { h = task >> 2; rg = task & 3; row0 = 0; T = MP; sout = outp(a) + OFF_WKVP + ((size_t)j * 32 + h) * 4096; }
        else { const int s = task - NPT, b = s >> 7; h = (s >> 2) & 31; rg = s & 3; row0 = MP + b * 64; T = 64; const size_t so = (((size_t)j * 16 + b) * 32 + h) * 4096; s0 = inp(a, I_WKV) + so; sout = outp(a) + OFF_WKVS + so; }
        const int nch = T / SC_T;
        LAS float* buf0 = (LAS float*)c.lds; LAS float* buf1 = (LAS float*)(c.lds + SC_BUF);
        const int jq = c.lane & 15, il = c.wave * 4 + (c.lane >> 4);
        f32x4 S = (f32x4){0.f, 0.f, 0.f, 0.f};
        if (c.wave < 4) { if (s0) S = *(const f32x4*)(s0 + (size_t)(rg * 16 + il) * 64 + 4 * jq); }
        else scan_load_chunk(a, j, first, row0, h, rg, buf0, c.tid - 256);
        __syncthreads();
        for (int ch = 0; ch < nch; ++ch) {
            LAS float* cur = (ch & 1) ? buf1 : buf0; LAS float* oth = (ch & 1) ? buf0 : buf1;
            if (c.wave < 4) {
                const LAS float* pr = cur + 4 * jq; LAS float* yb = cur + 5 * SC_T * 64 + SC_T * 16; const LAS float* pv = cur + 5 * SC_T * 64 + il;
                f32x4 r_[4], w_[4], k_[4], a_[4], b_[4]; float v_[4];
#define SC_LD(s, t) do { r_[s] = *(const LAS f32x4*)(pr + (t) * 64); w_[s] = *(const LAS f32x4*)(pr + (SC_T + (t)) * 64); k_[s] = *(const LAS f32x4*)(pr + (2 * SC_T + (t)) * 64); \
                         a_[s] = *(const LAS f32x4*)(pr + (3 * SC_T + (t)) * 64); b_[s] = *(const LAS f32x4*)(pr + (4 * SC_T + (t)) * 64); v_[s] = pv[(t) * 16]; } while (0)
#define DPP2(CTRL) do { pa += dpp_f<CTRL>(pa); yq += dpp_f<CTRL>(yq); } while (0)
                SC_LD(0, 0); SC_LD(1, 1); SC_LD(2, 2);
                float ykeep = 0.f, yq = 0.f;
                f32x2 S01 = (f32x2){S.x, S.y}, S23 = (f32x2){S.z, S.w};
#pragma unroll
                for (int t = 0; t < SC_T; ++t) {
                    const int s = t & 3;
                    if (t + 3 < SC_T) SC_LD((t + 3) & 3, t + 3);
                    f32x2 p = S01 * (f32x2){a_[s].x, a_[s].y}; p = S23 * (f32x2){a_[s].z, a_[s].w} + p;
                    float pa = p.x + p.y;
                    const f32x2 kv01 = (f32x2){k_[s].x, k_[s].y} * v_[s], kv23 = (f32x2){k_[s].z, k_[s].w} * v_[s];
                    DPP2(0xB1); DPP2(0x4E); DPP2(0x141); DPP2(0x140);
                    if (t > 0) { ykeep = (jq == ((t - 1) & 15)) ? yq : ykeep; if (((t - 1) & 15) == 15) yb[(t - 16 + jq) * 16 + il] = ykeep; }
                    S01 = S01 * (f32x2){w_[s].x, w_[s].y} + kv01; S23 = S23 * (f32x2){w_[s].z, w_[s].w} + kv23;
                    S01 = (f32x2){b_[s].x, b_[s].y} * pa + S01; S23 = (f32x2){b_[s].z, b_[s].w} * pa + S23;
                    f32x2 q2 = S01 * (f32x2){r_[s].x, r_[s].y}; q2 = S23 * (f32x2){r_[s].z, r_[s].w} + q2;
                    yq = q2.x + q2.y;
                }
                yq = reduce16(yq); ykeep = (jq == ((SC_T - 1) & 15)) ? yq : ykeep; yb[(SC_T - 16 + jq) * 16 + il] = ykeep;
                S = (f32x4){S01.x, S01.y, S23.x, S23.y};
#undef DPP2
#undef SC_LD
            } else {
                const int lt = c.tid - 256;
                if (ch > 0) scan_store_y(a, row0 + (ch - 1) * SC_T, h, rg, oth, lt);
                if (ch + 1 < nch) { LDS_WAIT(); scan_load_chunk(a, j, first, row0 + (ch + 1) * SC_T, h, rg, oth, lt); }
            }
            __syncthreads();
        }
        if (c.wave >= 4) scan_store_y(a, row0 + (nch - 1) * SC_T, h, rg, ((nch - 1) & 1) ? buf1 : buf0, c.tid - 256);
        else *(f32x4*)(sout + (size_t)(rg * 16 + il) * 64 + 4 * jq) = S;
        __syncthreads();
    }
}

__device__ __forceinline__ void post_phase(const Args& a, int j, const Ctx& c) {
    const bool first = (j == 0);
    const float* YS = (const float*)(wsp(a) + WS_YS); const float* R = (const float*)(wsp(a) + WS_R); const float* K = (const float*)(wsp(a) + WS_K); const float* V = (const float*)(wsp(a) + (first ? WS_V1 : WS_V3));
    const float* VF = (const float*)(wsp(a) + WS_V1); const bf16* AA = (const bf16*)(wsp(a) + WS_AA); const bf16* VG = (const bf16*)(wsp(a) + WS_VG); const bf16* GG = (const bf16*)(wsp(a) + WS_GG); bf16* YG = (bf16*)(wsp(a) + WS_YG);
    const float* kap = inp(a, I_KA) + (size_t)j * D; const float* rkp = inp(a, I_RK) + (size_t)j * D; const float* gng = inp(a, I_GNG) + (size_t)j * D; const float* gnb = inp(a, I_GNB) + (size_t)j * D;
    const int g = c.lane >> 4, l16 = c.lane & 15;
    for (int wi = c.gw; wi < M * 32 / 4; wi += c.NGW) { const int item = wi * 4 + g, row = item >> 5, h = item & 31, ch = h * 64 + l16 * 4; const size_t off = (size_t)row * D + ch;
        const f32x4 y = *(const f32x4*)(YS + off), r = *(const f32x4*)(R + off), k = *(const f32x4*)(K + off); f32x4 v = *(const f32x4*)(V + off);
        const v2u aw = *(const v2u*)(AA + off), gw2 = *(const v2u*)(GG + off);
        const f32x4 aa = (f32x4){bf_lo(aw.x), bf_hi(aw.x), bf_lo(aw.y), bf_hi(aw.y)}, gg = (f32x4){bf_lo(gw2.x), bf_hi(gw2.x), bf_lo(gw2.y), bf_hi(gw2.y)};
        if (!first) { const f32x4 vf = *(const f32x4*)(VF + off); const v2u vw = *(const v2u*)(VG + off); const f32x4 vg = (f32x4){bf_lo(vw.x), bf_hi(vw.x), bf_lo(vw.y), bf_hi(vw.y)}; v = v + (vf - v) * vg; }
        const f32x4 ka4 = *(const f32x4*)(kap + ch), rk4 = *(const f32x4*)(rkp + ch), g4 = *(const f32x4*)(gng + ch), b4 = *(const f32x4*)(gnb + ch);
        const f32x4 k2 = k * ((aa - 1.f) * ka4 + 1.f);
        const float mean = reduce16((y.x + y.y) + (y.z + y.w)) * (1.f / 64.f); const f32x4 dy = y - mean;
        const float var = reduce16((dy.x * dy.x + dy.y * dy.y) + (dy.z * dy.z + dy.w * dy.w)) * (1.f / 64.f);
        const float rstd = 1.f / sqrtf(var + GN_EPS);
        const f32x4 rk = r * k2 * rk4; const float bonus = reduce16((rk.x + rk.y) + (rk.z + rk.w));
        const f32x4 o = (dy * rstd * g4 + b4 + v * bonus) * gg;
        *(v2u*)(YG + off) = pk4(o); }
}

constexpr int N_PHASES = 1 + 12 * 4;
__host__ __device__ constexpr bool phase_exists(int ph) { return ph == 0 || (ph < N_PHASES && !((((ph - 1) / 12) & 1) == 0 && ((ph - 1) % 12) >= 2 && ((ph - 1) % 12) <= 4)); }

__global__ void __launch_bounds__(NTHREADS, 2) fwd_kernel(Args args) {
    extern __shared__ __attribute__((aligned(16))) unsigned char lds_raw[];
    LAS unsigned char* lds = (LAS unsigned char*)lds_raw;
    const int G = gridDim.x;
    const int lo = args.ph_lo, hi = args.ph_hi; const bool fused = (hi - lo) > 1;
    if (threadIdx.x < 64) ((LAS unsigned*)(lds + LDSCTL_OFF))[threadIdx.x] = 0u;
    __syncthreads();
    XcdBarrier bar; bar.bar = (unsigned*)(wsp(args) + WS_CTL) + CW_BAR; bar.x = 0; bar.st = nullptr;
    if (fused) bar = xcd_barrier_post((unsigned*)(wsp(args) + WS_CTL) + CW_BAR, (volatile LAS unsigned*)(lds + LDSCTL_OFF));
#ifndef PHMASK
#define PHMASK 0xFFFFu
#endif
#define SEL(b) (((PHMASK) >> (b)) & 1u)
#define IN(k) (lo <= (k) && (k) < hi)
#define SEAM() do { if (fused) xcd_barrier(bar); } while (0)

#ifndef PROBE_MASK
#define PROBE_MASK 0u
#endif
#define PROBE(b) (((PROBE_MASK) >> (b)) & 1u)
#define SITE(bit, ph, ...) do { if (SEL(bit) && IN(ph)) { { __VA_ARGS__ } SEAM(); if (PROBE(bit)) { { __VA_ARGS__ } SEAM(); } } } while (0)

    SITE(0, 0, const Ctx c = make_ctx(lds); p0_prologue(args, c););

    for (int L = 0; L < 4; ++L) {
        const int base = 1 + 12 * L, j = L >> 1;
#define ws wsp(args)
#define X ((float*)(wsp(args) + WS_X))
#define XB ((bf16*)(wsp(args) + WS_XB + (size_t)(L & 1) * SZ_X16))
#define XBN ((bf16*)(wsp(args) + WS_XB + (size_t)((L + 1) & 1) * SZ_X16))
#define Y ((float*)(wsp(args) + WS_Y))
        if ((L & 1) == 0) {
            SITE(1, base + 0,
                pg8::Gemm g{XB, (const bf16*)(ws + WS_WIN + j * SZ_WIN), M, EVEN_IN, D, D, 0ull, 0ull, 0};
                pg8::StaticOrder S; S.init(M, EVEN_IN, G, (int)blockIdx.x);
                EpiEvenIn E{(bf16*)(ws + WS_U), (bf16*)(ws + WS_ZV), (float*)(ws + WS_QF), outp(args), j};
                pg8::gemm_phase<EpiEvenIn, pg8::StaticOrder, true>(lds, g, S, E););
            SITE(2, base + 1, const Ctx c = make_ctx(lds); even_mix_phase(args, j, c););
            SITE(3, base + 5,
                pg8::Gemm g{(const bf16*)(ws + WS_AO), (const bf16*)(ws + WS_WOE + j * SZ_W22), M, D, D, D, 0ull, 0ull, 0};
                pg8::SplitOrder S; S.init(D, G, (int)blockIdx.x);
                EpiResid E{X, Y, (float*)(ws + WS_SLAB)};
                pg8::gemm_phase<EpiResid, pg8::SplitOrder, true>(lds, g, S, E););
        } else {
            SITE(4, base + 0, const Ctx c = make_ctx(lds); mix_phase(args, j, c););
            SITE(5, base + 1,
                pg8::Gemm g{(const bf16*)(ws + WS_MIX), (const bf16*)(ws + WS_W1T + j * SZ_W1T), M, N_O1, D, D, 0x2222222200000000ull, 0x0000534133333333ull, (size_t)M * D};
                pg8::StaticOrder S; S.init(M, N_O1, G, (int)blockIdx.x);
                EpiO1 E{(float*)(ws + WS_R), (float*)(ws + WS_K), (float*)(ws + (j == 0 ? WS_V1 : WS_V3)), (bf16*)(ws + WS_H1)};
                pg8::gemm_phase<EpiO1, pg8::StaticOrder, true>(lds, g, S, E););
            SITE(6, base + 2,
                pg8::Gemm g{(const bf16*)(ws + WS_H1), (const bf16*)(ws + WS_W2T + j * SZ_W2T), M, N_O2, 256, 512, 0ull, 0x1111111100000000ull, 256};
                pg8::StaticOrder S; S.init(M, N_O2, G, (int)blockIdx.x);
                EpiO2 E{(float*)(ws + WS_WD), (bf16*)(ws + WS_AA), (bf16*)(ws + WS_VG), (bf16*)(ws + WS_GG), inp(args, I_W0) + (size_t)j * D, inp(args, I_A0) + (size_t)j * D, j == 0 ? nullptr : inp(args, I_V0)};
                pg8::gemm_phase<EpiO2, pg8::StaticOrder, true>(lds, g, S, E););
            SITE(7, base + 3, const Ctx c = make_ctx(lds); scan_phase(args, j, c););
            SITE(8, base + 4, const Ctx c = make_ctx(lds); post_phase(args, j, c););
            SITE(9, base + 5,
                pg8::Gemm g{(const bf16*)(ws + WS_YG), (const bf16*)(ws + WS_WOC + j * SZ_W22), M, D, D, D, 0ull, 0ull, 0};
                pg8::SplitOrder S; S.init(D, G, (int)blockIdx.x);
                EpiResid E{X, Y, (float*)(ws + WS_SLAB)};
                pg8::gemm_phase<EpiResid, pg8::SplitOrder, true>(lds, g, S, E););
        }
        SITE(10, base + 6, const Ctx c = make_ctx(lds); ln_phase(Y, (const float*)(wsp(args) + WS_SLAB), inp(args, I_LN1G) + (size_t)L * D, inp(args, I_LN1B) + (size_t)L * D, X, XB, c););
        SITE(11, base + 7,
            pg8::Gemm g{XB, (const bf16*)(ws + WS_FIN + L * SZ_FIN), M, 2 * DFF, D, D, 0ull, 0ull, 0};
            pg8::StaticOrder S; S.init(M, 2 * DFF, G, (int)blockIdx.x);
            EpiFfnIn E{(bf16*)(ws + WS_HG), (bf16*)(ws + WS_HU), outp(args), L};
            pg8::gemm_phase<EpiFfnIn, pg8::StaticOrder, true>(lds, g, S, E););
        SITE(12, base + 8,
            { const Ctx c = make_ctx(lds); act_phase(args, L, c); }
            __syncthreads();
            pg8::Gemm g{(const bf16*)(ws + WS_PB + L * SZ_PB), (const bf16*)(ws + WS_WP + L * SZ_WP), M, D, PLE, PLE, 0ull, 0ull, 0};
            pg8::StaticOrder S; S.init(M, D, G, (int)blockIdx.x);
            EpiF32 E{(float*)(ws + WS_PPF), D};
            pg8::gemm_phase<EpiF32, pg8::StaticOrder, true>(lds, g, S, E););
        SITE(13, base + 9,
            pg8::Gemm g{(const bf16*)(ws + WS_ACT), (const bf16*)(ws + WS_FOUT + L * SZ_FOUT), M, D, DFF, DFF, 0ull, 0ull, 0};
            pg8::SplitOrder S; S.init(DFF, G, (int)blockIdx.x);
            EpiResid E{X, Y, (float*)(ws + WS_SLAB)};
            pg8::gemm_phase<EpiResid, pg8::SplitOrder, true>(lds, g, S, E););
        SITE(14, base + 10, const Ctx c = make_ctx(lds); ln_phase(Y, (const float*)(wsp(args) + WS_SLAB), inp(args, I_LN2G) + (size_t)L * D, inp(args, I_LN2B) + (size_t)L * D, X, XB, c););
        if (SEL(15) && IN(base + 11)) {
            pg8::Gemm g{XB, (const bf16*)(ws + WS_WG + L * SZ_W22), M, D, D, D, 0ull, 0ull, 0};
            pg8::StaticOrder S; S.init(M, D, G, (int)blockIdx.x);
            EpiPle E{X, XBN, (const float*)(ws + WS_PPF), L == 3 ? outp(args) : nullptr};
            pg8::gemm_phase<EpiPle, pg8::StaticOrder, true>(lds, g, S, E);
            SEAM();
        }
    }
#undef IN
#undef SEAM
#undef ws
#undef X
#undef XB
#undef XBN
#undef Y
}

extern "C" void kernel_launch(void* const* d_in, const int* in_sizes, int n_in, void* d_out, int out_size, void* d_ws, size_t ws_size, hipStream_t stream) {
    static int grid = 0;
    if (grid == 0) {
        if (n_in != N_IN || out_size != (int)OUT_END || ws_size < WS_END) { fprintf(stderr, "kernel_launch: unexpected problem shape (n_in %d, out %d, ws %zu; need %d, %zu, %zu)\n", n_in, out_size, ws_size, (int)N_IN, (size_t)OUT_END, (size_t)WS_END); grid = -1; return; }
        int dev = 0, cus = 0, per_cu = 0;
        if (hipGetDevice(&dev) != hipSuccess || hipDeviceGetAttribute(&cus, hipDeviceAttributeMultiprocessorCount, dev) != hipSuccess) { grid = -1; return; }
        if (hipFuncSetAttribute((const void*)fwd_kernel, hipFuncAttributeMaxDynamicSharedMemorySize, LDS_BYTES) != hipSuccess) { fprintf(stderr, "kernel_launch: hipFuncSetAttribute failed\n"); grid = -1; return; }
        if (hipOccupancyMaxActiveBlocksPerMultiprocessor(&per_cu, (const void*)fwd_kernel, NTHREADS, LDS_BYTES) != hipSuccess || per_cu < 1) fprintf(stderr, "kernel_launch: occupancy query reports %d\n", per_cu);
        (void)hipGetLastError();
        grid = cus;
    }
    if (grid < 0) return;
    (void)in_sizes;
    if (hipMemsetAsync((char*)d_ws + WS_CTL, 0, CTL_ZERO_BYTES, stream) != hipSuccess) return;
    Args a{};
    for (int i = 0; i < N_IN; ++i) a.in[i] = (const float*)d_in[i];
    a.out = (float*)d_out; a.ws = (unsigned char*)d_ws;
#if MK_ONE_LAUNCH
    a.ph_lo = 0; a.ph_hi = N_PHASES;
    hipLaunchKernelGGL(fwd_kernel, dim3(grid), dim3(NTHREADS), LDS_BYTES, stream, a);
#else
    for (int ph = 0; ph < N_PHASES; ++ph) { if (!phase_exists(ph)) continue; a.ph_lo = ph; a.ph_hi = ph + 1;
        hipLaunchKernelGGL(fwd_kernel, dim3(grid), dim3(NTHREADS), LDS_BYTES, stream, a); }
#endif
}
```

Before: 8.205 ms.

## Replace sequential RWKV scan with chunked MFMA scan and widen GEMM epilogues

Replaces the per-token RWKV-7 wkv scan with a three-phase chunked formulation: per-chunk intra-chunk work, a cross-chunk state chain using MFMA with hi/lo bf16 splits, and a chunk output correction. Extra workspace buffers hold the chunk states and queries, and the phase schedule grows from 12 to 14 phases per layer. Alongside this, the GEMM epilogues switch to permuted B rows so each lane writes 8 contiguous values, the FFN conv activation now processes 8 rows per thread and reuses the shifted inputs, and the inline-asm bf16 pack becomes a compiler builtin. The chunked scan trades serial latency for extra MFMA work and added precision risk from the bf16 hi/lo split, and it needs more phase barriers.

```diff
diff --git a/kernel.hip b/kernel.hip
--- a/kernel.hip
+++ b/kernel.hip
@@ -53,7 +53,7 @@
     __device__ __forceinline__ void done(const Unit&) const {}
 };
 
-__device__ __forceinline__ unsigned cvt_pk_bf16(float lo, float hi) { unsigned r; asm volatile("v_cvt_pk_bf16_f32 %0, %1, %2" : "=v"(r) : "v"(lo), "v"(hi)); return r; }
+__device__ __forceinline__ unsigned cvt_pk_bf16(float lo, float hi) { typedef float f2_t __attribute__((ext_vector_type(2))); typedef __bf16 b2_t __attribute__((ext_vector_type(2))); f2_t v = {lo, hi}; b2_t b = __builtin_convertvector(v, b2_t); return __builtin_bit_cast(unsigned, b); }
 
 template <class Epi, class Sched, bool ALIGN_EPI = false>
 __device__ __forceinline__ void gemm_phase(PG8_LAS unsigned char* lds, const Gemm g, const Sched& S, const Epi& E) {
@@ -175,9 +175,14 @@
 constexpr size_t WS_U = WS_SCR, WS_ZV = WS_U + SZ_H16, WS_QF = WS_ZV + SZ_H16, WS_AO = WS_QF + 2 * SZ_H16, WS_EVEN_END = WS_AO + SZ_X16;
 constexpr size_t WS_MIX = WS_SCR, WS_R = WS_MIX + 6 * SZ_X16, WS_K = WS_R + SZ_X32, WS_V3 = WS_K + SZ_X32, WS_H1 = WS_V3 + SZ_X32, WS_WD = WS_H1 + SZ_H1, WS_AA = WS_WD + SZ_X32,
                  WS_VG = WS_AA + SZ_X16, WS_GG = WS_VG + SZ_X16, WS_ODD_END = WS_GG + SZ_X16, WS_YS = WS_MIX, WS_YG = WS_MIX + SZ_X32;
+constexpr size_t WS_SC = WS_WD;
+static_assert(4608ull * 16384 <= SZ_X32, "chunk states fit the decay buffer");
+constexpr size_t WS_CQ = WS_MIX + SZ_X32 + SZ_X16;
 constexpr size_t SZ_SLAB = (size_t)MS * D * 4, WS_SLAB = WS_ODD_END;
 constexpr size_t WS_HG = WS_SCR, WS_HU = WS_HG + SZ_FF16, WS_ACT = WS_HU + SZ_FF16, WS_PPF = WS_ACT + SZ_FF16, WS_FFN_END = WS_PPF + SZ_X32;
-constexpr size_t WS_END = WS_SLAB + 7 * SZ_SLAB;
+constexpr size_t WS_CRP = WS_SLAB + 7 * SZ_SLAB;
+constexpr size_t WS_END = WS_CRP + 4608ull * 16384;
+static_assert(WS_CQ + 4608ull * 16384 <= WS_R, "chunk Q inside the mixes");
 static_assert(WS_FFN_END <= WS_SLAB && WS_EVEN_END <= WS_SLAB, "overlays below the slabs");
 static_assert(WS_END <= 1568358400ull, "workspace map exceeds the guaranteed d_ws size");
 constexpr int CW_BAR = 4096;
@@ -300,24 +305,25 @@
             asm volatile("" ::: "memory"); }
 }
 
+__device__ __forceinline__ v4u pk8(f32x4 a, f32x4 b) { v4u w; w.x = cvt_pk_bf16(a.x, a.y); w.y = cvt_pk_bf16(a.z, a.w); w.z = cvt_pk_bf16(b.x, b.y); w.w = cvt_pk_bf16(b.z, b.w); return w; }
 struct EpiEvenIn {
-    static constexpr bool PERM = false;
+    static constexpr bool PERM = true;
     bf16* U; bf16* ZV; float* QF; float* out; int j;
     __device__ __forceinline__ void operator()(const f32x4 (&acc)[2][2][4][2], const pg8::Unit& u, int wr, int wc, int fr, int fq) const {
         const int grp = u.pn >> 2;
-        if (grp == 0) epi_each(acc, u, wr, wc, fr, fq, [&](int row, int col, f32x4 v) { *(v2u*)(U + (size_t)row * 1024 + col) = pk4(gelu4(v)); });
-        else if (grp == 1) epi_each(acc, u, wr, wc, fr, fq, [&](int row, int col, f32x4 v) { *(v2u*)(ZV + (size_t)row * 1024 + (col - 1024)) = pk4(gelu4(v)); });
-        else if (grp == 2) epi_each(acc, u, wr, wc, fr, fq, [&](int row, int col, f32x4 v) { *(f32x4*)(QF + (size_t)row * 1024 + (col - 2048)) = v; });
+        if (grp == 0) epi_each8(acc, u, wr, wc, fr, fq, [&](int row, int col, f32x4 v0, f32x4 v1) { *(v4u*)(U + (size_t)row * 1024 + col) = pk8(gelu4(v0), gelu4(v1)); });
+        else if (grp == 1) epi_each8(acc, u, wr, wc, fr, fq, [&](int row, int col, f32x4 v0, f32x4 v1) { *(v4u*)(ZV + (size_t)row * 1024 + (col - 1024)) = pk8(gelu4(v0), gelu4(v1)); });
+        else if (grp == 2) epi_each8(acc, u, wr, wc, fr, fq, [&](int row, int col, f32x4 v0, f32x4 v1) { float* d = QF + (size_t)row * 1024 + (col - 2048); *(f32x4*)d = v0; *(f32x4*)(d + 4) = v1; });
         else { float* bp = out + (grp == 3 ? OFF_KP : OFF_VP) + (size_t)j * MP * 1024; float* bs = out + (grp == 3 ? OFF_KS : OFF_VS) + (size_t)j * MS * 1024; const int c0 = grp == 3 ? 3072 : 4096;
-            epi_each(acc, u, wr, wc, fr, fq, [&](int row, int col, f32x4 v) { float* d = row < MP ? bp + (size_t)row * 1024 : bs + (size_t)(row - MP) * 1024; *(f32x4*)(d + (col - c0)) = v; }); }
+            epi_each8(acc, u, wr, wc, fr, fq, [&](int row, int col, f32x4 v0, f32x4 v1) { float* d = (row < MP ? bp + (size_t)row * 1024 : bs + (size_t)(row - MP) * 1024) + (col - c0); *(f32x4*)d = v0; *(f32x4*)(d + 4) = v1; }); }
     }
 };
 struct EpiResid {
-    static constexpr bool PERM = false;
+    static constexpr bool PERM = true;
     const float* X; float* Y; float* SL;
     __device__ __forceinline__ void operator()(const f32x4 (&acc)[2][2][4][2], const pg8::Unit& u, int wr, int wc, int fr, int fq) const {
-        if (u.sp == 0) epi_each(acc, u, wr, wc, fr, fq, [&](int row, int col, f32x4 v) { const size_t o = (size_t)row * D + col; const f32x4 x = *(const f32x4*)(X + o); *(f32x4*)(Y + o) = x * ALPHA + v; });
-        else { float* sl = SL + (size_t)(u.sp - 1) * MS * D; epi_each(acc, u, wr, wc, fr, fq, [&](int row, int col, f32x4 v) { *(f32x4*)(sl + (size_t)(row - MP) * D + col) = v; }); }
+        if (u.sp == 0) epi_each8(acc, u, wr, wc, fr, fq, [&](int row, int col, f32x4 v0, f32x4 v1) { const size_t o = (size_t)row * D + col; const f32x4 x0 = *(const f32x4*)(X + o), x1 = *(const f32x4*)(X + o + 4); *(f32x4*)(Y + o) = x0 * ALPHA + v0; *(f32x4*)(Y + o + 4) = x1 * ALPHA + v1; });
+        else { float* sl = SL + (size_t)(u.sp - 1) * MS * D; epi_each8(acc, u, wr, wc, fr, fq, [&](int row, int col, f32x4 v0, f32x4 v1) { float* d = sl + (size_t)(row - MP) * D + col; *(f32x4*)d = v0; *(f32x4*)(d + 4) = v1; }); }
     }
 };
 struct EpiFfnIn {
@@ -338,49 +344,51 @@
     }
 };
 struct EpiF32 {
-    static constexpr bool PERM = false;
+    static constexpr bool PERM = true;
     float* C; int ldc;
     __device__ __forceinline__ void operator()(const f32x4 (&acc)[2][2][4][2], const pg8::Unit& u, int wr, int wc, int fr, int fq) const {
-        epi_each(acc, u, wr, wc, fr, fq, [&](int row, int col, f32x4 v) { *(f32x4*)(C + (size_t)row * ldc + col) = v; });
+        epi_each8(acc, u, wr, wc, fr, fq, [&](int row, int col, f32x4 v0, f32x4 v1) { float* d = C + (size_t)row * ldc + col; *(f32x4*)d = v0; *(f32x4*)(d + 4) = v1; });
     }
 };
 struct EpiPle {
-    static constexpr bool PERM = false;
+    static constexpr bool PERM = true;
     float* X; bf16* XB; const float* PPF; float* yout;
     __device__ __forceinline__ void operator()(const f32x4 (&acc)[2][2][4][2], const pg8::Unit& u, int wr, int wc, int fr, int fq) const {
-        epi_each(acc, u, wr, wc, fr, fq, [&](int row, int col, f32x4 v) { const size_t o = (size_t)row * D + col; const f32x4 x = *(const f32x4*)(X + o), pp = *(const f32x4*)(PPF + o);
-            f32x4 r; r.x = x.x + sigmoid_f(v.x) * pp.x; r.y = x.y + sigmoid_f(v.y) * pp.y; r.z = x.z + sigmoid_f(v.z) * pp.z; r.w = x.w + sigmoid_f(v.w) * pp.w;
-            *(f32x4*)(X + o) = r; *(v2u*)(XB + o) = pk4(r); if (yout) *(f32x4*)(yout + o) = r; });
+        epi_each8(acc, u, wr, wc, fr, fq, [&](int row, int col, f32x4 v0, f32x4 v1) { const size_t o = (size_t)row * D + col; const f32x4 x0 = *(const f32x4*)(X + o), x1 = *(const f32x4*)(X + o + 4), p0 = *(const f32x4*)(PPF + o), p1 = *(const f32x4*)(PPF + o + 4);
+            f32x4 r0, r1; r0.x = x0.x + sigmoid_f(v0.x) * p0.x; r0.y = x0.y + sigmoid_f(v0.y) * p0.y; r0.z = x0.z + sigmoid_f(v0.z) * p0.z; r0.w = x0.w + sigmoid_f(v0.w) * p0.w;
+            r1.x = x1.x + sigmoid_f(v1.x) * p1.x; r1.y = x1.y + sigmoid_f(v1.y) * p1.y; r1.z = x1.z + sigmoid_f(v1.z) * p1.z; r1.w = x1.w + sigmoid_f(v1.w) * p1.w;
+            *(f32x4*)(X + o) = r0; *(f32x4*)(X + o + 4) = r1; *(v4u*)(XB + o) = pk8(r0, r1); if (yout) { *(f32x4*)(yout + o) = r0; *(f32x4*)(yout + o + 4) = r1; } });
     }
 };
 struct EpiO1 {
-    static constexpr bool PERM = false;
+    static constexpr bool PERM = true;
     float* R; float* K; float* V; bf16* H1;
     __device__ __forceinline__ void operator()(const f32x4 (&acc)[2][2][4][2], const pg8::Unit& u, int wr, int wc, int fr, int fq) const {
         const int pn = u.pn;
-        if (pn < 8) epi_each(acc, u, wr, wc, fr, fq, [&](int row, int col, f32x4 v) { *(f32x4*)(R + (size_t)row * D + col) = v; });
-        else if (pn < 16) epi_each(acc, u, wr, wc, fr, fq, [&](int row, int col, f32x4 v) { *(f32x4*)(K + (size_t)row * D + (col - 2048)) = v; });
-        else if (pn < 24) epi_each(acc, u, wr, wc, fr, fq, [&](int row, int col, f32x4 v) { *(f32x4*)(V + (size_t)row * D + (col - 4096)) = v; });
+        if (pn < 8) epi_each8(acc, u, wr, wc, fr, fq, [&](int row, int col, f32x4 v0, f32x4 v1) { float* d = R + (size_t)row * D + col; *(f32x4*)d = v0; *(f32x4*)(d + 4) = v1; });
+        else if (pn < 16) epi_each8(acc, u, wr, wc, fr, fq, [&](int row, int col, f32x4 v0, f32x4 v1) { float* d = K + (size_t)row * D + (col - 2048); *(f32x4*)d = v0; *(f32x4*)(d + 4) = v1; });
+        else if (pn < 24) epi_each8(acc, u, wr, wc, fr, fq, [&](int row, int col, f32x4 v0, f32x4 v1) { float* d = V + (size_t)row * D + (col - 4096); *(f32x4*)d = v0; *(f32x4*)(d + 4) = v1; });
         else {
             const int t = pn - 24; const int lim = t == 3 ? 256 : (t == 2 ? 64 : 96), off = t == 3 ? 256 : 96 * t; const bool ident = (t == 1 || t == 2); const float c1 = t == 0 ? -2.f : -1.f, m = t == 0 ? 2.f : 1.f, ad = t == 0 ? -1.f : 0.f;
-            epi_each(acc, u, wr, wc, fr, fq, [&](int row, int col, f32x4 v) { const int lc = col - pn * 256; if (lc < lim) { f32x4 o = v;
-                if (!ident) { o.x = m / (1.f + __expf(c1 * v.x)) + ad; o.y = m / (1.f + __expf(c1 * v.y)) + ad; o.z = m / (1.f + __expf(c1 * v.z)) + ad; o.w = m / (1.f + __expf(c1 * v.w)) + ad; }
-                *(v2u*)(H1 + (size_t)row * 512 + off + lc) = pk4(o); } }); }
+            epi_each8(acc, u, wr, wc, fr, fq, [&](int row, int col, f32x4 v0, f32x4 v1) { const int lc = col - pn * 256; if (lc < lim) { f32x4 o0 = v0, o1 = v1;
+                if (!ident) { o0.x = m / (1.f + __expf(c1 * v0.x)) + ad; o0.y = m / (1.f + __expf(c1 * v0.y)) + ad; o0.z = m / (1.f + __expf(c1 * v0.z)) + ad; o0.w = m / (1.f + __expf(c1 * v0.w)) + ad;
+                              o1.x = m / (1.f + __expf(c1 * v1.x)) + ad; o1.y = m / (1.f + __expf(c1 * v1.y)) + ad; o1.z = m / (1.f + __expf(c1 * v1.z)) + ad; o1.w = m / (1.f + __expf(c1 * v1.w)) + ad; }
+                *(v4u*)(H1 + (size_t)row * 512 + off + lc) = pk8(o0, o1); } }); }
     }
 };
+__device__ __forceinline__ f32x4 sig4(f32x4 b, f32x4 v) { return (f32x4){sigmoid_f(b.x + v.x), sigmoid_f(b.y + v.y), sigmoid_f(b.z + v.z), sigmoid_f(b.w + v.w)}; }
 struct EpiO2 {
-    static constexpr bool PERM = false;
+    static constexpr bool PERM = true;
     float* WD; bf16* AA; bf16* VG; bf16* GG; const float* w0; const float* a0; const float* v0;
     __device__ __forceinline__ void operator()(const f32x4 (&acc)[2][2][4][2], const pg8::Unit& u, int wr, int wc, int fr, int fq) const {
         const int grp = u.pn >> 3;
-        if (grp == 0) epi_each(acc, u, wr, wc, fr, fq, [&](int row, int col, f32x4 v) { const f32x4 b = *(const f32x4*)(w0 + col); f32x4 r;
-            r.x = __expf(-0.6065306597126334f * sigmoid_f(b.x + v.x)); r.y = __expf(-0.6065306597126334f * sigmoid_f(b.y + v.y)); r.z = __expf(-0.6065306597126334f * sigmoid_f(b.z + v.z)); r.w = __expf(-0.6065306597126334f * sigmoid_f(b.w + v.w));
-            *(f32x4*)(WD + (size_t)row * D + col) = r; });
-        else if (grp == 1) epi_each(acc, u, wr, wc, fr, fq, [&](int row, int col, f32x4 v) { const int c = col - 2048; const f32x4 b = *(const f32x4*)(a0 + c);
-            f32x4 r = (f32x4){sigmoid_f(b.x + v.x), sigmoid_f(b.y + v.y), sigmoid_f(b.z + v.z), sigmoid_f(b.w + v.w)}; *(v2u*)(AA + (size_t)row * D + c) = pk4(r); });
-        else if (grp == 2) { if (v0) epi_each(acc, u, wr, wc, fr, fq, [&](int row, int col, f32x4 v) { const int c = col - 4096; const f32x4 b = *(const f32x4*)(v0 + c);
-            f32x4 r = (f32x4){sigmoid_f(b.x + v.x), sigmoid_f(b.y + v.y), sigmoid_f(b.z + v.z), sigmoid_f(b.w + v.w)}; *(v2u*)(VG + (size_t)row * D + c) = pk4(r); }); }
-        else epi_each(acc, u, wr, wc, fr, fq, [&](int row, int col, f32x4 v) { const int c = col - 6144; *(v2u*)(GG + (size_t)row * D + c) = pk4(v); });
+        if (grp == 0) epi_each8(acc, u, wr, wc, fr, fq, [&](int row, int col, f32x4 x0, f32x4 x1) { const f32x4 b0 = *(const f32x4*)(w0 + col), b1 = *(const f32x4*)(w0 + col + 4);
+            float* d = WD + (size_t)row * D + col; *(f32x4*)d = sig4(b0, x0) * -0.6065306597126334f; *(f32x4*)(d + 4) = sig4(b1, x1) * -0.6065306597126334f; });
+        else if (grp == 1) epi_each8(acc, u, wr, wc, fr, fq, [&](int row, int col, f32x4 x0, f32x4 x1) { const int c = col - 2048; const f32x4 b0 = *(const f32x4*)(a0 + c), b1 = *(const f32x4*)(a0 + c + 4);
+            *(v4u*)(AA + (size_t)row * D + c) = pk8(sig4(b0, x0), sig4(b1, x1)); });
+        else if (grp == 2) { if (v0) epi_each8(acc, u, wr, wc, fr, fq, [&](int row, int col, f32x4 x0, f32x4 x1) { const int c = col - 4096; const f32x4 b0 = *(const f32x4*)(v0 + c), b1 = *(const f32x4*)(v0 + c + 4);
+            *(v4u*)(VG + (size_t)row * D + c) = pk8(sig4(b0, x0), sig4(b1, x1)); }); }
+        else epi_each8(acc, u, wr, wc, fr, fq, [&](int row, int col, f32x4 x0, f32x4 x1) { const int c = col - 6144; *(v4u*)(GG + (size_t)row * D + c) = pk8(x0, x1); });
     }
 };
 
@@ -483,26 +491,25 @@
     const bf16* HG = (const bf16*)(wsp(a) + WS_HG); const bf16* HU = (const bf16*)(wsp(a) + WS_HU); bf16* ACT = (bf16*)(wsp(a) + WS_ACT);
     const float* cw = inp(a, I_FCW) + (size_t)layer * 3 * DFF; const float* cb = inp(a, I_FCB) + (size_t)layer * DFF; const float* cst = inp(a, I_CONV);
     constexpr int C8 = DFF / 8;
-    for (int idx = c.gtid; idx < M * C8; idx += c.NT) { const int row = idx / C8, col = (idx % C8) * 8;
-        const int t = row < MP ? row : ((row - MP) & 63); const float* cprev = row < MP ? nullptr : cst + (((size_t)layer * 16 + ((row - MP) >> 6)) * 2) * DFF;
-        float h2[8], h1[8], h0[8], hu[8], w0[8], w1[8], w2[8], bb[8];
-        unpack8(*(const v4u*)(HG + (size_t)row * DFF + col), h2); unpack8(*(const v4u*)(HU + (size_t)row * DFF + col), hu);
-        if (t >= 1) unpack8(*(const v4u*)(HG + (size_t)(row - 1) * DFF + col), h1);
-        else if (cprev) load8f(cprev + DFF + col, h1);
+    for (int idx = c.gtid; idx < (M / 8) * C8; idx += c.NT) { const int rb = idx / C8, col = (idx % C8) * 8, row0 = rb * 8;
+        const int t0 = row0 < MP ? row0 : ((row0 - MP) & 63); const float* cprev = row0 < MP ? nullptr : cst + (((size_t)layer * 16 + ((row0 - MP) >> 6)) * 2) * DFF;
+        float w0[8], w1[8], w2[8], bb[8], hm2[8], hm1[8];
+        load8f(cw + col, w0); load8f(cw + DFF + col, w1); load8f(cw + 2 * DFF + col, w2); load8f(cb + col, bb);
+        if (t0 >= 2) { unpack8(*(const v4u*)(HG + (size_t)(row0 - 2) * DFF + col), hm2); unpack8(*(const v4u*)(HG + (size_t)(row0 - 1) * DFF + col), hm1); }
+        else if (cprev) { load8f(cprev + col, hm2); load8f(cprev + DFF + col, hm1); }
         else {
 #pragma unroll
-            for (int e = 0; e < 8; ++e) h1[e] = 0.f; }
-        if (t >= 2) unpack8(*(const v4u*)(HG + (size_t)(row - 2) * DFF + col), h0);
-        else if (cprev) load8f(cprev + (t == 1 ? DFF : 0) + col, h0);
-        else {
-#pragma unroll
-            for (int e = 0; e < 8; ++e) h0[e] = 0.f; }
-        load8f(cw + col, w0); load8f(cw + DFF + col, w1); load8f(cw + 2 * DFF + col, w2); load8f(cb + col, bb);
-        float o[8];
-#pragma unroll
-        for (int e = 0; e < 8; ++e) { const float hc = bb[e] + h0[e] * w0[e] + h1[e] * w1[e] + h2[e] * w2[e]; o[e] = gelu_f(hc) * hu[e]; }
-        v4u w; w.x = cvt_pk_bf16(o[0], o[1]); w.y = cvt_pk_bf16(o[2], o[3]); w.z = cvt_pk_bf16(o[4], o[5]); w.w = cvt_pk_bf16(o[6], o[7]);
-        *(v4u*)(ACT + (size_t)row * DFF + col) = w; }
+            for (int e = 0; e < 8; ++e) { hm2[e] = 0.f; hm1[e] = 0.f; } }
+        v4u hgv[8], huv[8];
+#pragma unroll
+        for (int rr = 0; rr < 8; ++rr) { hgv[rr] = *(const v4u*)(HG + (size_t)(row0 + rr) * DFF + col); huv[rr] = *(const v4u*)(HU + (size_t)(row0 + rr) * DFF + col); }
+#pragma unroll
+        for (int rr = 0; rr < 8; ++rr) { float h[8], hu[8], o[8]; unpack8(hgv[rr], h); unpack8(huv[rr], hu);
+#pragma unroll
+            for (int e = 0; e < 8; ++e) { const float hc = bb[e] + hm2[e] * w0[e] + hm1[e] * w1[e] + h[e] * w2[e]; o[e] = gelu_f(hc) * hu[e]; hm2[e] = hm1[e]; hm1[e] = h[e]; }
+            v4u w; w.x = cvt_pk_bf16(o[0], o[1]); w.y = cvt_pk_bf16(o[2], o[3]); w.z = cvt_pk_bf16(o[4], o[5]); w.w = cvt_pk_bf16(o[6], o[7]);
+            *(v4u*)(ACT + (size_t)(row0 + rr) * DFF + col) = w; }
+    }
 }
 
 __device__ __forceinline__ void spatial_task(const Args& a, int j, int row0, int n, int h, const Ctx& c) {
@@ -647,94 +654,226 @@
     }
 }
 
-constexpr int SC_T = 32;
-constexpr int SC_BUF = (5 * SC_T * 64 + 2 * SC_T * 16) * 4;
-__device__ __forceinline__ void scan_load_chunk(const Args& a, int j, bool first, int row_base, int h, int rg, LAS float* buf, int lt) {
-    const int s = lt >> 3, sub = lt & 7, c0 = sub * 8; const size_t off = (size_t)(row_base + s) * D + h * 64 + c0; const int ch = h * 64 + c0;
-    float r[8], k[8], v[8], w[8], aa[8], kkp[8], kap[8];
-    load8f((const float*)(wsp(a) + WS_R) + off, r); load8f((const float*)(wsp(a) + WS_K) + off, k); load8f((const float*)(wsp(a) + (first ? WS_V1 : WS_V3)) + off, v); load8f((const float*)(wsp(a) + WS_WD) + off, w);
-    unpack8(*(const v4u*)((const bf16*)(wsp(a) + WS_AA) + off), aa);
-    load8f(inp(a, I_KK) + (size_t)j * D + ch, kkp); load8f(inp(a, I_KA) + (size_t)j * D + ch, kap);
-    if (!first) { float vf[8], vg[8]; load8f((const float*)(wsp(a) + WS_V1) + off, vf); unpack8(*(const v4u*)((const bf16*)(wsp(a) + WS_VG) + off), vg);
-#pragma unroll
-        for (int e = 0; e < 8; ++e) v[e] = v[e] + (vf[e] - v[e]) * vg[e]; }
-    float kk[8], ss = 0.f;
-#pragma unroll
-    for (int e = 0; e < 8; ++e) { kk[e] = k[e] * kkp[e]; ss += kk[e] * kk[e]; }
-    ss = reduce8(ss);
-    const float inv = 1.f / fmaxf(sqrtf(ss), 1e-12f);
-    LAS float* pr = buf + s * 64 + c0; LAS float* pw = pr + SC_T * 64; LAS float* pk = pw + SC_T * 64; LAS float* pa = pk + SC_T * 64; LAS float* pb = pa + SC_T * 64;
-    float o_k[8], o_a[8], o_b[8];
-#pragma unroll
-    for (int e = 0; e < 8; ++e) { const float kn = kk[e] * inv; o_k[e] = k[e] * (1.f + (aa[e] - 1.f) * kap[e]); o_a[e] = -kn; o_b[e] = kn * aa[e]; }
-#pragma unroll
-    for (int q = 0; q < 2; ++q) { *(LAS f32x4*)(pr + 4 * q) = (f32x4){r[4 * q], r[4 * q + 1], r[4 * q + 2], r[4 * q + 3]}; *(LAS f32x4*)(pw + 4 * q) = (f32x4){w[4 * q], w[4 * q + 1], w[4 * q + 2], w[4 * q + 3]};
-        *(LAS f32x4*)(pk + 4 * q) = (f32x4){o_k[4 * q], o_k[4 * q + 1], o_k[4 * q + 2], o_k[4 * q + 3]}; *(LAS f32x4*)(pa + 4 * q) = (f32x4){o_a[4 * q], o_a[4 * q + 1], o_a[4 * q + 2], o_a[4 * q + 3]};
-        *(LAS f32x4*)(pb + 4 * q) = (f32x4){o_b[4 * q], o_b[4 * q + 1], o_b[4 * q + 2], o_b[4 * q + 3]}; }
-    if ((sub >> 1) == rg) { LAS float* pv = buf + 5 * SC_T * 64 + s * 16 + (sub & 1) * 8;
-        *(LAS f32x4*)pv = (f32x4){v[0], v[1], v[2], v[3]}; *(LAS f32x4*)(pv + 4) = (f32x4){v[4], v[5], v[6], v[7]}; }
-}
-__device__ __forceinline__ void scan_store_y(const Args& a, int row_base, int h, int rg, const LAS float* buf, int lt) {
-    const LAS float* yb = buf + 5 * SC_T * 64 + SC_T * 16; float* YS = (float*)(wsp(a) + WS_YS);
-#pragma unroll
-    for (int k = 0; k < 2; ++k) { const int idx = lt + 256 * k, s = idx >> 4, i = idx & 15; YS[(size_t)(row_base + s) * D + h * 64 + rg * 16 + i] = yb[s * 16 + i]; }
-}
-__device__ __forceinline__ void scan_phase(const Args& a, int j, const Ctx& c) {
-    const bool first = (j == 0); const int G = gridDim.x, bid = blockIdx.x;
-    constexpr int NPT = 128, NST = 2048;
-    for (int it = 0;; ++it) {
-        int task;
-        if (G > NPT) { if (bid < NPT) { if (it > 0) break; task = bid; } else { task = NPT + (bid - NPT) + it * (G - NPT); if (task >= NPT + NST) break; } }
-        else { task = bid + it * G; if (task >= NPT + NST) break; }
-        int h, rg, row0, T; const float* s0 = nullptr; float* sout;
-        if (task < NPT) { h = task >> 2; rg = task & 3; row0 = 0; T = MP; sout = outp(a) + OFF_WKVP + ((size_t)j * 32 + h) * 4096; }
-        else { const int s = task - NPT, b = s >> 7; h = (s >> 2) & 31; rg = s & 3; row0 = MP + b * 64; T = 64; const size_t so = (((size_t)j * 16 + b) * 32 + h) * 4096; s0 = inp(a, I_WKV) + so; sout = outp(a) + OFF_WKVS + so; }
-        const int nch = T / SC_T;
-        LAS float* buf0 = (LAS float*)c.lds; LAS float* buf1 = (LAS float*)(c.lds + SC_BUF);
-        const int jq = c.lane & 15, il = c.wave * 4 + (c.lane >> 4);
-        f32x4 S = (f32x4){0.f, 0.f, 0.f, 0.f};
-        if (c.wave < 4) { if (s0) S = *(const f32x4*)(s0 + (size_t)(rg * 16 + il) * 64 + 4 * jq); }
-        else scan_load_chunk(a, j, first, row0, h, rg, buf0, c.tid - 256);
+constexpr int CK_P = 144, CK_IMG = 64 * CK_P;
+enum { IM_AT = 0, IM_RT, IM_BH, IM_KH, IM_VM, IM_BT, IM_KT, IM_AAK, IM_ARB, IM_ARK, IM_XA, IM_XB, IM_TA, IM_TB, IM_COUNT };
+constexpr int CK_SCR = IM_COUNT * CK_IMG, CK_WLE = CK_SCR + 16384;
+static_assert(CK_WLE + 256 <= LDSCTL_OFF, "chunk phase LDS map");
+constexpr int N_CHUNKS = 4096 + 512;
+__device__ __forceinline__ s16x8 op_row(const LAS unsigned char* img, int row, int ks, int kq) { return *(const LAS s16x8*)(img + row * CK_P + (32 * ks + 8 * kq) * 2); }
+__device__ __forceinline__ s16x8 op_tr(const LAS unsigned char* img, int col0, int ks, int kq, int i16) {
+    const LAS unsigned char* p = img + (32 * ks + 8 * kq + (i16 >> 2)) * CK_P + (col0 + 4 * (i16 & 3)) * 2; const s16x4 lo = tr_read(p), hi = tr_read(p + 4 * CK_P);
+    return (s16x8){lo[0], lo[1], lo[2], lo[3], hi[0], hi[1], hi[2], hi[3]}; }
+template <bool ATR, bool BTR> __device__ __forceinline__ void mm2(const LAS unsigned char* Ai, const LAS unsigned char* Bi, int mt0, int nt, int i16, int kq, f32x4& c0, f32x4& c1) {
+#pragma unroll
+    for (int ks = 0; ks < 2; ++ks) {
+        const s16x8 b = BTR ? op_tr(Bi, 16 * nt, ks, kq, i16) : op_row(Bi, 16 * nt + i16, ks, kq);
+        const s16x8 a0 = ATR ? op_tr(Ai, 16 * mt0, ks, kq, i16) : op_row(Ai, 16 * mt0 + i16, ks, kq);
+        const s16x8 a1 = ATR ? op_tr(Ai, 16 * mt0 + 16, ks, kq, i16) : op_row(Ai, 16 * mt0 + 16 + i16, ks, kq);
+        c0 = __builtin_amdgcn_mfma_f32_16x16x32_bf16(a0, b, c0, 0, 0, 0); c1 = __builtin_amdgcn_mfma_f32_16x16x32_bf16(a1, b, c1, 0, 0, 0); }
+}
+__device__ __forceinline__ void st_timg(LAS unsigned char* img, int mt, int nt, int i16, int q, f32x4 v) { *(LAS v2u*)(img + (16 * nt + i16) * CK_P + (16 * mt + 4 * q) * 2) = pk4(v); }
+__device__ __forceinline__ f32x4 ld_timg(const LAS unsigned char* img, int mt, int nt, int i16, int q) { const v2u w = *(const LAS v2u*)(img + (16 * nt + i16) * CK_P + (16 * mt + 4 * q) * 2); return (f32x4){bf_lo(w.x), bf_hi(w.x), bf_lo(w.y), bf_hi(w.y)}; }
+
+struct ChunkRaw { f32x4 r[2], k[2], v[2], lw[2], vf[2], kkp[2], kap[2]; v4u aa, vg; };
+__device__ __forceinline__ void chunk_load(const Args& a, int j, bool first, int row0, int h, int tid, ChunkRaw& R) {
+    const int t = tid >> 3, c0 = (tid & 7) * 8; const size_t off = (size_t)(row0 + t) * D + h * 64 + c0; const int ch = h * 64 + c0;
+    const f32x4* pr = (const f32x4*)((const float*)(wsp(a) + WS_R) + off); const f32x4* pk = (const f32x4*)((const float*)(wsp(a) + WS_K) + off); const f32x4* pv = (const f32x4*)((const float*)(wsp(a) + (first ? WS_V1 : WS_V3)) + off);
+    const f32x4* pw = (const f32x4*)((const float*)(wsp(a) + WS_WD) + off); const f32x4* pkk = (const f32x4*)(inp(a, I_KK) + (size_t)j * D + ch); const f32x4* pka = (const f32x4*)(inp(a, I_KA) + (size_t)j * D + ch);
+    R.r[0] = pr[0]; R.r[1] = pr[1]; R.k[0] = pk[0]; R.k[1] = pk[1]; R.v[0] = pv[0]; R.v[1] = pv[1]; R.lw[0] = pw[0]; R.lw[1] = pw[1]; R.kkp[0] = pkk[0]; R.kkp[1] = pkk[1]; R.kap[0] = pka[0]; R.kap[1] = pka[1];
+    R.aa = *(const v4u*)((const bf16*)(wsp(a) + WS_AA) + off);
+    if (!first) { const f32x4* pf = (const f32x4*)((const float*)(wsp(a) + WS_V1) + off); R.vf[0] = pf[0]; R.vf[1] = pf[1]; R.vg = *(const v4u*)((const bf16*)(wsp(a) + WS_VG) + off); }
+}
+__device__ __forceinline__ void f8(const f32x4 (&x)[2], float (&f)[8]) { f[0] = x[0].x; f[1] = x[0].y; f[2] = x[0].z; f[3] = x[0].w; f[4] = x[1].x; f[5] = x[1].y; f[6] = x[1].z; f[7] = x[1].w; }
+__device__ __forceinline__ void chunk_prep(const ChunkRaw& R, bool first, const Ctx& c) {
+    LAS unsigned char* L = c.lds;
+#define IMG(k) (L + (k) * CK_IMG)
+    LAS float* scr = (LAS float*)(L + CK_SCR); LAS float* segt = (LAS float*)IMG(IM_XB); LAS float* wle = (LAS float*)(L + CK_WLE);
+    const int tid = c.tid, t = tid >> 3, sub = tid & 7, c0 = sub * 8;
+    float r[8], kp[8], v[8], lw[8], av[8], bv[8];
+    { float k[8], aa[8], kkp[8], kap[8]; f8(R.r, r); f8(R.k, k); f8(R.v, v); f8(R.lw, lw); f8(R.kkp, kkp); f8(R.kap, kap); unpack8(R.aa, aa);
+      if (!first) { float vf[8], vg[8]; f8(R.vf, vf); unpack8(R.vg, vg);
+#pragma unroll
+          for (int e = 0; e < 8; ++e) v[e] = v[e] + (vf[e] - v[e]) * vg[e]; }
+      float kk[8], ss = 0.f;
+#pragma unroll
+      for (int e = 0; e < 8; ++e) { kk[e] = k[e] * kkp[e]; ss += kk[e] * kk[e]; }
+      ss = reduce8(ss); const float inv = 1.f / fmaxf(sqrtf(ss), 1e-12f);
+#pragma unroll
+      for (int e = 0; e < 8; ++e) { const float kn = kk[e] * inv; av[e] = -kn; bv[e] = kn * aa[e]; kp[e] = k[e] * (1.f + (aa[e] - 1.f) * kap[e]); } }
+    *(LAS f32x4*)(scr + t * 64 + c0) = (f32x4){lw[0], lw[1], lw[2], lw[3]}; *(LAS f32x4*)(scr + t * 64 + c0 + 4) = (f32x4){lw[4], lw[5], lw[6], lw[7]};
+    __syncthreads();
+    { const int jj = tid & 63, seg = tid >> 6; float run = 0.f;
+#pragma unroll
+      for (int u = 0; u < 8; ++u) { run += scr[(8 * seg + u) * 64 + jj]; scr[(8 * seg + u) * 64 + jj] = run; }
+      segt[seg * 64 + jj] = run; }
+    __syncthreads();
+    { float cum[8], tot[8];
+      { const f32x4 x0 = *(const LAS f32x4*)(scr + t * 64 + c0), x1 = *(const LAS f32x4*)(scr + t * 64 + c0 + 4); cum[0] = x0.x; cum[1] = x0.y; cum[2] = x0.z; cum[3] = x0.w; cum[4] = x1.x; cum[5] = x1.y; cum[6] = x1.z; cum[7] = x1.w; }
+#pragma unroll
+      for (int e = 0; e < 8; ++e) tot[e] = 0.f;
+#pragma unroll
+      for (int sg = 0; sg < 8; ++sg) { const f32x4 x0 = *(const LAS f32x4*)(segt + sg * 64 + c0), x1 = *(const LAS f32x4*)(segt + sg * 64 + c0 + 4); const float xs[8] = {x0.x, x0.y, x0.z, x0.w, x1.x, x1.y, x1.z, x1.w};
+#pragma unroll
+          for (int e = 0; e < 8; ++e) { tot[e] += xs[e]; if (sg < (t >> 3)) cum[e] += xs[e]; } }
+      float oA[8], oB[8], oK[8], oR[8], oBh[8], oKh[8];
+#pragma unroll
+      for (int e = 0; e < 8; ++e) { const float en = __expf(-cum[e]), eh = __expf(tot[e] - cum[e]);
+          oA[e] = av[e] * __expf(cum[e] - lw[e]); oB[e] = bv[e] * en; oK[e] = kp[e] * en; oR[e] = r[e] * __expf(cum[e]); oBh[e] = bv[e] * eh; oKh[e] = kp[e] * eh; }
+      const int io = t * CK_P + c0 * 2;
+#define ST8(k, ARR) do { *(LAS s16x8*)(IMG(k) + io) = pack8(ARR[0], ARR[1], ARR[2], ARR[3], ARR[4], ARR[5], ARR[6], ARR[7]); } while (0)
+      ST8(IM_AT, oA); ST8(IM_BT, oB); ST8(IM_KT, oK); ST8(IM_RT, oR); ST8(IM_BH, oBh); ST8(IM_KH, oKh); ST8(IM_VM, v);
+#undef ST8
+      if (t == 0) {
+#pragma unroll
+          for (int e = 0; e < 8; ++e) wle[c0 + e] = __expf(tot[e]); } }
+    __syncthreads();
+#undef IMG
+}
+__device__ __forceinline__ void chunk_mats(const Args& a, int cid, int row0, int h, const Ctx& c) {
+    LAS unsigned char* L = c.lds;
+#define IMG(k) (L + (k) * CK_IMG)
+    LAS float* wle = (LAS float*)(L + CK_WLE);
+    const int w = c.wave, lane = c.lane, i16 = lane & 15, q = lane >> 4, mt0 = 2 * (w & 1), nt = w >> 1;
+    const f32x4 z4 = (f32x4){0.f, 0.f, 0.f, 0.f};
+    f32x4 T0, T1;
+    { f32x4 ab0 = z4, ab1 = z4, ak0 = z4, ak1 = z4, rb0 = z4, rb1 = z4, rk0 = z4, rk1 = z4;
+      mm2<false, false>(IMG(IM_BT), IMG(IM_AT), mt0, nt, i16, q, ab0, ab1); mm2<false, false>(IMG(IM_KT), IMG(IM_AT), mt0, nt, i16, q, ak0, ak1);
+      mm2<false, false>(IMG(IM_BT), IMG(IM_RT), mt0, nt, i16, q, rb0, rb1); mm2<false, false>(IMG(IM_KT), IMG(IM_RT), mt0, nt, i16, q, rk0, rk1);
+      const int tc = 16 * nt + i16;
+#pragma unroll
+      for (int rr = 0; rr < 4; ++rr) { const int s0 = 16 * mt0 + 4 * q + rr, s1 = s0 + 16;
+          ab0[rr] = s0 < tc ? ab0[rr] : 0.f; ab1[rr] = s1 < tc ? ab1[rr] : 0.f; ak0[rr] = s0 < tc ? ak0[rr] : 0.f; ak1[rr] = s1 < tc ? ak1[rr] : 0.f;
+          rb0[rr] = s0 <= tc ? rb0[rr] : 0.f; rb1[rr] = s1 <= tc ? rb1[rr] : 0.f; rk0[rr] = s0 <= tc ? rk0[rr] : 0.f; rk1[rr] = s1 <= tc ? rk1[rr] : 0.f;
+          T0[rr] = ab0[rr] + (s0 == tc ? 1.f : 0.f); T1[rr] = ab1[rr] + (s1 == tc ? 1.f : 0.f); }
+      st_timg(IMG(IM_XA), mt0, nt, i16, q, ab0); st_timg(IMG(IM_XA), mt0 + 1, nt, i16, q, ab1); st_timg(IMG(IM_AAK), mt0, nt, i16, q, ak0); st_timg(IMG(IM_AAK), mt0 + 1, nt, i16, q, ak1);
+      st_timg(IMG(IM_ARB), mt0, nt, i16, q, rb0); st_timg(IMG(IM_ARB), mt0 + 1, nt, i16, q, rb1); st_timg(IMG(IM_ARK), mt0, nt, i16, q, rk0); st_timg(IMG(IM_ARK), mt0 + 1, nt, i16, q, rk1);
+      st_timg(IMG(IM_TA), mt0, nt, i16, q, T0); st_timg(IMG(IM_TA), mt0 + 1, nt, i16, q, T1); }
+    __syncthreads();
+#pragma unroll
+    for (int st = 1; st <= 6; ++st) {
+        LAS unsigned char* Xs = IMG((st & 1) ? IM_XA : IM_XB); LAS unsigned char* Xd = IMG((st & 1) ? IM_XB : IM_XA); LAS unsigned char* Ts = IMG((st & 1) ? IM_TB : IM_TA); LAS unsigned char* Td = IMG((st & 1) ? IM_TA : IM_TB);
+        if (st <= 5) { f32x4 x0 = z4, x1 = z4; mm2<true, false>(Xs, Xs, mt0, nt, i16, q, x0, x1); st_timg(Xd, mt0, nt, i16, q, x0); st_timg(Xd, mt0 + 1, nt, i16, q, x1); }
+        if (st >= 2) { mm2<true, false>(Ts, Xs, mt0, nt, i16, q, T0, T1); st_timg(Td, mt0, nt, i16, q, T0); st_timg(Td, mt0 + 1, nt, i16, q, T1); }
         __syncthreads();
-        for (int ch = 0; ch < nch; ++ch) {
-            LAS float* cur = (ch & 1) ? buf1 : buf0; LAS float* oth = (ch & 1) ? buf0 : buf1;
-            if (c.wave < 4) {
-                const LAS float* pr = cur + 4 * jq; LAS float* yb = cur + 5 * SC_T * 64 + SC_T * 16; const LAS float* pv = cur + 5 * SC_T * 64 + il;
-                f32x4 r_[4], w_[4], k_[4], a_[4], b_[4]; float v_[4];
-#define SC_LD(s, t) do { r_[s] = *(const LAS f32x4*)(pr + (t) * 64); w_[s] = *(const LAS f32x4*)(pr + (SC_T + (t)) * 64); k_[s] = *(const LAS f32x4*)(pr + (2 * SC_T + (t)) * 64); \
-                         a_[s] = *(const LAS f32x4*)(pr + (3 * SC_T + (t)) * 64); b_[s] = *(const LAS f32x4*)(pr + (4 * SC_T + (t)) * 64); v_[s] = pv[(t) * 16]; } while (0)
-#define DPP2(CTRL) do { pa += dpp_f<CTRL>(pa); yq += dpp_f<CTRL>(yq); } while (0)
-                SC_LD(0, 0); SC_LD(1, 1); SC_LD(2, 2);
-                float ykeep = 0.f, yq = 0.f;
-                f32x2 S01 = (f32x2){S.x, S.y}, S23 = (f32x2){S.z, S.w};
-#pragma unroll
-                for (int t = 0; t < SC_T; ++t) {
-                    const int s = t & 3;
-                    if (t + 3 < SC_T) SC_LD((t + 3) & 3, t + 3);
-                    f32x2 p = S01 * (f32x2){a_[s].x, a_[s].y}; p = S23 * (f32x2){a_[s].z, a_[s].w} + p;
-                    float pa = p.x + p.y;
-                    const f32x2 kv01 = (f32x2){k_[s].x, k_[s].y} * v_[s], kv23 = (f32x2){k_[s].z, k_[s].w} * v_[s];
-                    DPP2(0xB1); DPP2(0x4E); DPP2(0x141); DPP2(0x140);
-                    if (t > 0) { ykeep = (jq == ((t - 1) & 15)) ? yq : ykeep; if (((t - 1) & 15) == 15) yb[(t - 16 + jq) * 16 + il] = ykeep; }
-                    S01 = S01 * (f32x2){w_[s].x, w_[s].y} + kv01; S23 = S23 * (f32x2){w_[s].z, w_[s].w} + kv23;
-                    S01 = (f32x2){b_[s].x, b_[s].y} * pa + S01; S23 = (f32x2){b_[s].z, b_[s].w} * pa + S23;
-                    f32x2 q2 = S01 * (f32x2){r_[s].x, r_[s].y}; q2 = S23 * (f32x2){r_[s].z, r_[s].w} + q2;
-                    yq = q2.x + q2.y;
-                }
-                yq = reduce16(yq); ykeep = (jq == ((SC_T - 1) & 15)) ? yq : ykeep; yb[(SC_T - 16 + jq) * 16 + il] = ykeep;
-                S = (f32x4){S01.x, S01.y, S23.x, S23.y};
-#undef DPP2
-#undef SC_LD
-            } else {
-                const int lt = c.tid - 256;
-                if (ch > 0) scan_store_y(a, row0 + (ch - 1) * SC_T, h, rg, oth, lt);
-                if (ch + 1 < nch) { LDS_WAIT(); scan_load_chunk(a, j, first, row0 + (ch + 1) * SC_T, h, rg, oth, lt); }
+    }
+    { f32x4 h0 = z4, h1 = z4, g0 = z4, g1 = z4;
+      mm2<true, false>(IMG(IM_AT), IMG(IM_TB), mt0, nt, i16, q, h0, h1); mm2<true, false>(IMG(IM_AAK), IMG(IM_TB), mt0, nt, i16, q, g0, g1);
+      st_timg(IMG(IM_BT), mt0, nt, i16, q, h0); st_timg(IMG(IM_BT), mt0 + 1, nt, i16, q, h1); st_timg(IMG(IM_KT), mt0, nt, i16, q, g0); st_timg(IMG(IM_KT), mt0 + 1, nt, i16, q, g1); }
+    __syncthreads();
+    unsigned char* crp = wsp(a) + WS_CRP + (size_t)cid * 16384; unsigned char* cq = wsp(a) + WS_CQ + (size_t)cid * 16384;
+    { f32x4 p0 = ld_timg(IMG(IM_RT), mt0, nt, i16, q), p1 = ld_timg(IMG(IM_RT), mt0 + 1, nt, i16, q), h0 = ld_timg(IMG(IM_ARK), mt0, nt, i16, q), h1 = ld_timg(IMG(IM_ARK), mt0 + 1, nt, i16, q);
+      mm2<true, false>(IMG(IM_BT), IMG(IM_ARB), mt0, nt, i16, q, p0, p1); mm2<true, false>(IMG(IM_KT), IMG(IM_ARB), mt0, nt, i16, q, h0, h1);
+      *(s16x8*)(crp + ((nt * 2 + (w & 1)) * 64 + lane) * 16) = pack8(p0.x, p0.y, p0.z, p0.w, p1.x, p1.y, p1.z, p1.w);
+      st_timg(IMG(IM_XA), mt0, nt, i16, q, h0); st_timg(IMG(IM_XA), mt0 + 1, nt, i16, q, h1); }
+    { f32x4 p0 = z4, p1 = z4, m0, m1; const int jc = 16 * nt + i16;
+#pragma unroll
+      for (int rr = 0; rr < 4; ++rr) { const int s0 = 16 * mt0 + 4 * q + rr, s1 = s0 + 16; if (s0 == jc) p0[rr] = wle[jc]; if (s1 == jc) p1[rr] = wle[jc];
+          m0[rr] = __uint_as_float((unsigned)*(const LAS unsigned short*)(IMG(IM_KH) + s0 * CK_P + jc * 2) << 16); m1[rr] = __uint_as_float((unsigned)*(const LAS unsigned short*)(IMG(IM_KH) + s1 * CK_P + jc * 2) << 16); }
+      mm2<true, true>(IMG(IM_BT), IMG(IM_BH), mt0, nt, i16, q, p0, p1); mm2<true, true>(IMG(IM_KT), IMG(IM_BH), mt0, nt, i16, q, m0, m1);
+      *(s16x8*)(crp + 8192 + ((nt * 2 + (w & 1)) * 64 + lane) * 16) = pack8(p0.x, p0.y, p0.z, p0.w, p1.x, p1.y, p1.z, p1.w);
+      st_timg(IMG(IM_XB), mt0, nt, i16, q, m0); st_timg(IMG(IM_XB), mt0 + 1, nt, i16, q, m1); }
+    __syncthreads();
+    { f32x4 q0 = z4, q1 = z4, y0 = z4, y1 = z4;
+      mm2<false, true>(IMG(IM_XB), IMG(IM_VM), mt0, nt, i16, q, q0, q1); mm2<false, true>(IMG(IM_XA), IMG(IM_VM), mt0, nt, i16, q, y0, y1);
+      *(f32x4*)(cq + ((nt * 4 + mt0) * 64 + lane) * 16) = q0; *(f32x4*)(cq + ((nt * 4 + mt0 + 1) * 64 + lane) * 16) = q1;
+      float* ys = (float*)(wsp(a) + WS_YS) + (size_t)row0 * D + h * 64 + 16 * nt + i16;
+#pragma unroll
+      for (int rr = 0; rr < 4; ++rr) { ys[(size_t)(16 * mt0 + 4 * q + rr) * D] = y0[rr]; ys[(size_t)(16 * mt0 + 16 + 4 * q + rr) * D] = y1[rr]; } }
+    __syncthreads();
+#undef IMG
+}
+__device__ __forceinline__ void chunk_decode(int task, int& h, int& row0) { if (task < 4096) { h = task & 31; row0 = (task >> 5) * 64; } else { const int s = task - 4096; h = s & 31; row0 = MP + (s >> 5) * 64; } }
+__device__ __forceinline__ void chunk_phase(const Args& a, int j, const Ctx& c) {
+    const bool first = (j == 0); ChunkRaw R; int h, row0;
+    int task = blockIdx.x; if (task < N_CHUNKS) { chunk_decode(task, h, row0); chunk_load(a, j, first, row0, h, c.tid, R); }
+    for (; task < N_CHUNKS; task += gridDim.x) {
+        chunk_prep(R, first, c);
+        const int ch = h, cr = row0, nxt = task + gridDim.x;
+        if (nxt < N_CHUNKS) { chunk_decode(nxt, h, row0); chunk_load(a, j, first, row0, h, c.tid, R); }
+        chunk_mats(a, task, cr, ch, c);
+    }
+}
+constexpr int CH_SLOT = 24576, CH_NSLOT = 5, CH_D = 4;
+__device__ __forceinline__ void chain_pack(const f32x4 (&S)[4], s16x8 (&hi)[2], s16x8 (&lo)[2]) {
+#pragma unroll
+    for (int ks = 0; ks < 2; ++ks) { const f32x4 u0 = S[2 * ks], u1 = S[2 * ks + 1]; v4u wv; wv.x = cvt_pk_bf16(u0.x, u0.y); wv.y = cvt_pk_bf16(u0.z, u0.w); wv.z = cvt_pk_bf16(u1.x, u1.y); wv.w = cvt_pk_bf16(u1.z, u1.w);
+        hi[ks] = __builtin_bit_cast(s16x8, wv);
+        lo[ks] = pack8(u0.x - bf_lo(wv.x), u0.y - bf_hi(wv.x), u0.z - bf_lo(wv.y), u0.w - bf_hi(wv.y), u1.x - bf_lo(wv.z), u1.y - bf_hi(wv.z), u1.z - bf_lo(wv.w), u1.w - bf_hi(wv.w)); }
+}
+__device__ __forceinline__ void chain_store_state(unsigned char* sc, int cid, int rg, int lane, const s16x8 (&hi)[2], const s16x8 (&lo)[2]) {
+    unsigned char* p = sc + ((size_t)(cid * 4 + rg) * 4) * 1024 + lane * 16; *(s16x8*)p = hi[0]; *(s16x8*)(p + 1024) = hi[1]; *(s16x8*)(p + 2048) = lo[0]; *(s16x8*)(p + 3072) = lo[1];
+}
+__device__ __forceinline__ void chain_phase(const Args& a, int j, const Ctx& c) {
+    const int G = gridDim.x, bid = blockIdx.x, lane = c.lane, i16 = lane & 15, q = lane >> 4;
+    unsigned char* sc = wsp(a) + WS_SC; const unsigned char* crp = wsp(a) + WS_CRP; const unsigned char* cqb = wsp(a) + WS_CQ;
+    if (bid < 32 && G > 32) {
+        const int h = bid; LAS unsigned char* ring = c.lds;
+        if (c.wave >= 4) {
+            const int lw = c.wave - 4;
+#define CH_ISSUE(cc_) do { const size_t cid_ = (size_t)(cc_) * 32 + h; LAS unsigned char* sl_ = ring + ((cc_) % CH_NSLOT) * CH_SLOT; \
+            _Pragma("unroll") for (int e_ = 0; e_ < 6; ++e_) { const int pc_ = lw * 6 + e_; const unsigned char* g_ = (pc_ < 8 ? crp + cid_ * 16384 + 8192 + pc_ * 1024 : cqb + cid_ * 16384 + (pc_ - 8) * 1024) + lane * 16; \
+                __builtin_amdgcn_global_load_lds((const unsigned*)g_, (LAS unsigned*)(sl_ + pc_ * 1024), 16, 0, 0); } } while (0)
+#pragma unroll
+            for (int cc = 0; cc < CH_D; ++cc) CH_ISSUE(cc);
+            asm volatile("s_waitcnt vmcnt(18)" ::: "memory");
+            __builtin_amdgcn_s_barrier();
+            for (int cc = 0; cc < 128; ++cc) {
+                if (cc + CH_D < 128) { CH_ISSUE(cc + CH_D); asm volatile("s_waitcnt vmcnt(18)" ::: "memory"); } else asm volatile("s_waitcnt vmcnt(0)" ::: "memory");
+                __builtin_amdgcn_s_barrier();
             }
-            __syncthreads();
+#undef CH_ISSUE
+        } else {
+            const int rg = c.wave; f32x4 S[4];
+#pragma unroll
+            for (int m = 0; m < 4; ++m) S[m] = (f32x4){0.f, 0.f, 0.f, 0.f};
+            __builtin_amdgcn_s_barrier();
+            for (int cc = 0; cc < 128; ++cc) {
+                const LAS unsigned char* sl = ring + (cc % CH_NSLOT) * CH_SLOT;
+                s16x8 hi[2], lo[2]; chain_pack(S, hi, lo); chain_store_state(sc, cc * 32 + h, rg, lane, hi, lo);
+#pragma unroll
+                for (int m = 0; m < 4; ++m) { f32x4 n = *(const LAS f32x4*)(sl + 8192 + ((rg * 4 + m) * 64 + lane) * 16);
+#pragma unroll
+                    for (int ks = 0; ks < 2; ++ks) { const s16x8 pf = *(const LAS s16x8*)(sl + ((m * 2 + ks) * 64 + lane) * 16);
+                        n = __builtin_amdgcn_mfma_f32_16x16x32_bf16(pf, hi[ks], n, 0, 0, 0); n = __builtin_amdgcn_mfma_f32_16x16x32_bf16(pf, lo[ks], n, 0, 0, 0); }
+                    S[m] = n; }
+                asm volatile("s_waitcnt lgkmcnt(0)" ::: "memory");
+                __builtin_amdgcn_s_barrier();
+            }
+            float* sout = outp(a) + OFF_WKVP + ((size_t)j * 32 + h) * 4096; const int i = rg * 16 + i16;
+#pragma unroll
+            for (int m = 0; m < 4; ++m) *(f32x4*)(sout + (size_t)i * 64 + 16 * m + 4 * q) = S[m];
         }
-        if (c.wave >= 4) scan_store_y(a, row0 + (nch - 1) * SC_T, h, rg, ((nch - 1) & 1) ? buf1 : buf0, c.tid - 256);
-        else *(f32x4*)(sout + (size_t)(rg * 16 + il) * 64 + 4 * jq) = S;
-        __syncthreads();
+    } else {
+        const int nb = (G > 32) ? G - 32 : G, rank = ((G > 32) ? bid - 32 : bid) * 8 + c.wave;
+        for (int s = rank; s < 2048; s += nb * 8) { const int b = s >> 7, h = (s >> 2) & 31, rg = s & 3, cid = 4096 + b * 32 + h, i = rg * 16 + i16; const size_t so = (((size_t)j * 16 + b) * 32 + h) * 4096;
+            const float* s0 = inp(a, I_WKV) + so; float* sout = outp(a) + OFF_WKVS + so; f32x4 S[4];
+#pragma unroll
+            for (int m = 0; m < 4; ++m) S[m] = *(const f32x4*)(s0 + (size_t)i * 64 + 16 * m + 4 * q);
+            s16x8 hi[2], lo[2]; chain_pack(S, hi, lo); chain_store_state(sc, cid, rg, lane, hi, lo);
+#pragma unroll
+            for (int m = 0; m < 4; ++m) { f32x4 n = *(const f32x4*)(cqb + (size_t)cid * 16384 + ((rg * 4 + m) * 64 + lane) * 16);
+#pragma unroll
+                for (int ks = 0; ks < 2; ++ks) { const s16x8 pf = *(const s16x8*)(crp + (size_t)cid * 16384 + 8192 + ((m * 2 + ks) * 64 + lane) * 16);
+                    n = __builtin_amdgcn_mfma_f32_16x16x32_bf16(pf, hi[ks], n, 0, 0, 0); n = __builtin_amdgcn_mfma_f32_16x16x32_bf16(pf, lo[ks], n, 0, 0, 0); }
+                *(f32x4*)(sout + (size_t)i * 64 + 16 * m + 4 * q) = n; }
+        }
+    }
+}
+__device__ __forceinline__ void ychunk_phase(const Args& a, const Ctx& c) {
+    const int lane = c.lane, i16 = lane & 15, q = lane >> 4;
+    const unsigned char* sc = wsp(a) + WS_SC; const unsigned char* crp = wsp(a) + WS_CRP; float* YS = (float*)(wsp(a) + WS_YS);
+    for (int wt = c.gw; wt < N_CHUNKS * 4; wt += c.NGW) { const int cid = wt >> 2, rg = wt & 3; int h, row0; if (cid < 4096) { h = cid & 31; row0 = (cid >> 5) * 64; } else { const int s = cid - 4096; h = s & 31; row0 = MP + (s >> 5) * 64; }
+        const unsigned char* sp = sc + ((size_t)(cid * 4 + rg) * 4) * 1024 + lane * 16; const s16x8 hi0 = *(const s16x8*)sp, hi1 = *(const s16x8*)(sp + 1024), lo0 = *(const s16x8*)(sp + 2048), lo1 = *(const s16x8*)(sp + 3072);
+        float* ys = YS + (size_t)row0 * D + h * 64 + rg * 16 + i16;
+#pragma unroll
+        for (int m = 0; m < 4; ++m) { const s16x8 r0 = *(const s16x8*)(crp + (size_t)cid * 16384 + ((m * 2) * 64 + lane) * 16), r1 = *(const s16x8*)(crp + (size_t)cid * 16384 + ((m * 2 + 1) * 64 + lane) * 16);
+            f32x4 y;
+#pragma unroll
+            for (int rr = 0; rr < 4; ++rr) y[rr] = ys[(size_t)(16 * m + 4 * q + rr) * D];
+            y = __builtin_amdgcn_mfma_f32_16x16x32_bf16(r0, hi0, y, 0, 0, 0); y = __builtin_amdgcn_mfma_f32_16x16x32_bf16(r0, lo0, y, 0, 0, 0);
+            y = __builtin_amdgcn_mfma_f32_16x16x32_bf16(r1, hi1, y, 0, 0, 0); y = __builtin_amdgcn_mfma_f32_16x16x32_bf16(r1, lo1, y, 0, 0, 0);
+#pragma unroll
+            for (int rr = 0; rr < 4; ++rr) ys[(size_t)(16 * m + 4 * q + rr) * D] = y[rr]; }
     }
 }
 
@@ -759,8 +898,9 @@
         *(v2u*)(YG + off) = pk4(o); }
 }
 
-constexpr int N_PHASES = 1 + 12 * 4;
-__host__ __device__ constexpr bool phase_exists(int ph) { return ph == 0 || (ph < N_PHASES && !((((ph - 1) / 12) & 1) == 0 && ((ph - 1) % 12) >= 2 && ((ph - 1) % 12) <= 4)); }
+constexpr int PH_PER_LAYER = 14;
+constexpr int N_PHASES = 1 + PH_PER_LAYER * 4;
+__host__ __device__ constexpr bool phase_exists(int ph) { return ph == 0 || (ph < N_PHASES && !((((ph - 1) / PH_PER_LAYER) & 1) == 0 && ((ph - 1) % PH_PER_LAYER) >= 2 && ((ph - 1) % PH_PER_LAYER) <= 6)); }
 
 __global__ void __launch_bounds__(NTHREADS, 2) fwd_kernel(Args args) {
     extern __shared__ __attribute__((aligned(16))) unsigned char lds_raw[];
@@ -772,7 +912,7 @@
     XcdBarrier bar; bar.bar = (unsigned*)(wsp(args) + WS_CTL) + CW_BAR; bar.x = 0; bar.st = nullptr;
     if (fused) bar = xcd_barrier_post((unsigned*)(wsp(args) + WS_CTL) + CW_BAR, (volatile LAS unsigned*)(lds + LDSCTL_OFF));
 #ifndef PHMASK
-#define PHMASK 0xFFFFu
+#define PHMASK 0xFFFFFFFFu
 #endif
 #define SEL(b) (((PHMASK) >> (b)) & 1u)
 #define IN(k) (lo <= (k) && (k) < hi)
@@ -787,7 +927,7 @@
     SITE(0, 0, const Ctx c = make_ctx(lds); p0_prologue(args, c););
 
     for (int L = 0; L < 4; ++L) {
-        const int base = 1 + 12 * L, j = L >> 1;
+        const int base = 1 + PH_PER_LAYER * L, j = L >> 1;
 #define ws wsp(args)
 #define X ((float*)(wsp(args) + WS_X))
 #define XB ((bf16*)(wsp(args) + WS_XB + (size_t)(L & 1) * SZ_X16))
@@ -800,7 +940,7 @@
                 EpiEvenIn E{(bf16*)(ws + WS_U), (bf16*)(ws + WS_ZV), (float*)(ws + WS_QF), outp(args), j};
                 pg8::gemm_phase<EpiEvenIn, pg8::StaticOrder, true>(lds, g, S, E););
             SITE(2, base + 1, const Ctx c = make_ctx(lds); even_mix_phase(args, j, c););
-            SITE(3, base + 5,
+            SITE(3, base + 7,
                 pg8::Gemm g{(const bf16*)(ws + WS_AO), (const bf16*)(ws + WS_WOE + j * SZ_W22), M, D, D, D, 0ull, 0ull, 0};
                 pg8::SplitOrder S; S.init(D, G, (int)blockIdx.x);
                 EpiResid E{X, Y, (float*)(ws + WS_SLAB)};
@@ -817,34 +957,36 @@
                 pg8::StaticOrder S; S.init(M, N_O2, G, (int)blockIdx.x);
                 EpiO2 E{(float*)(ws + WS_WD), (bf16*)(ws + WS_AA), (bf16*)(ws + WS_VG), (bf16*)(ws + WS_GG), inp(args, I_W0) + (size_t)j * D, inp(args, I_A0) + (size_t)j * D, j == 0 ? nullptr : inp(args, I_V0)};
                 pg8::gemm_phase<EpiO2, pg8::StaticOrder, true>(lds, g, S, E););
-            SITE(7, base + 3, const Ctx c = make_ctx(lds); scan_phase(args, j, c););
-            SITE(8, base + 4, const Ctx c = make_ctx(lds); post_phase(args, j, c););
-            SITE(9, base + 5,
+            SITE(7, base + 3, const Ctx c = make_ctx(lds); chunk_phase(args, j, c););
+            SITE(16, base + 4, const Ctx c = make_ctx(lds); chain_phase(args, j, c););
+            if (SEL(7) && IN(base + 5)) { const Ctx c = make_ctx(lds); ychunk_phase(args, c); SEAM(); }
+            SITE(8, base + 6, const Ctx c = make_ctx(lds); post_phase(args, j, c););
+            SITE(9, base + 7,
                 pg8::Gemm g{(const bf16*)(ws + WS_YG), (const bf16*)(ws + WS_WOC + j * SZ_W22), M, D, D, D, 0ull, 0ull, 0};
                 pg8::SplitOrder S; S.init(D, G, (int)blockIdx.x);
                 EpiResid E{X, Y, (float*)(ws + WS_SLAB)};
                 pg8::gemm_phase<EpiResid, pg8::SplitOrder, true>(lds, g, S, E););
         }
-        SITE(10, base + 6, const Ctx c = make_ctx(lds); ln_phase(Y, (const float*)(wsp(args) + WS_SLAB), inp(args, I_LN1G) + (size_t)L * D, inp(args, I_LN1B) + (size_t)L * D, X, XB, c););
-        SITE(11, base + 7,
+        SITE(10, base + 8, const Ctx c = make_ctx(lds); ln_phase(Y, (const float*)(wsp(args) + WS_SLAB), inp(args, I_LN1G) + (size_t)L * D, inp(args, I_LN1B) + (size_t)L * D, X, XB, c););
+        SITE(11, base + 9,
             pg8::Gemm g{XB, (const bf16*)(ws + WS_FIN + L * SZ_FIN), M, 2 * DFF, D, D, 0ull, 0ull, 0};
             pg8::StaticOrder S; S.init(M, 2 * DFF, G, (int)blockIdx.x);
             EpiFfnIn E{(bf16*)(ws + WS_HG), (bf16*)(ws + WS_HU), outp(args), L};
             pg8::gemm_phase<EpiFfnIn, pg8::StaticOrder, true>(lds, g, S, E););
-        SITE(12, base + 8,
+        SITE(12, base + 10,
             { const Ctx c = make_ctx(lds); act_phase(args, L, c); }
             __syncthreads();
             pg8::Gemm g{(const bf16*)(ws + WS_PB + L * SZ_PB), (const bf16*)(ws + WS_WP + L * SZ_WP), M, D, PLE, PLE, 0ull, 0ull, 0};
             pg8::StaticOrder S; S.init(M, D, G, (int)blockIdx.x);
             EpiF32 E{(float*)(ws + WS_PPF), D};
             pg8::gemm_phase<EpiF32, pg8::StaticOrder, true>(lds, g, S, E););
-        SITE(13, base + 9,
+        SITE(13, base + 11,
             pg8::Gemm g{(const bf16*)(ws + WS_ACT), (const bf16*)(ws + WS_FOUT + L * SZ_FOUT), M, D, DFF, DFF, 0ull, 0ull, 0};
             pg8::SplitOrder S; S.init(DFF, G, (int)blockIdx.x);
             EpiResid E{X, Y, (float*)(ws + WS_SLAB)};
             pg8::gemm_phase<EpiResid, pg8::SplitOrder, true>(lds, g, S, E););
-        SITE(14, base + 10, const Ctx c = make_ctx(lds); ln_phase(Y, (const float*)(wsp(args) + WS_SLAB), inp(args, I_LN2G) + (size_t)L * D, inp(args, I_LN2B) + (size_t)L * D, X, XB, c););
-        if (SEL(15) && IN(base + 11)) {
+        SITE(14, base + 12, const Ctx c = make_ctx(lds); ln_phase(Y, (const float*)(wsp(args) + WS_SLAB), inp(args, I_LN2G) + (size_t)L * D, inp(args, I_LN2B) + (size_t)L * D, X, XB, c););
+        if (SEL(15) && IN(base + 13)) {
             pg8::Gemm g{XB, (const bf16*)(ws + WS_WG + L * SZ_W22), M, D, D, D, 0ull, 0ull, 0};
             pg8::StaticOrder S; S.init(M, D, G, (int)blockIdx.x);
             EpiPle E{X, XBN, (const float*)(ws + WS_PPF), L == 3 ? outp(args) : nullptr};
```

Measured after the change: 7.323 ms. -10.8%, faster.
